# Kernel optimization log

Hardware: AMD Instinct MI355X
Metric: run time of the kernel (lower is better)

Reference implementation:

```python
"""Hybrid bidirectional encoder block (Hymba-style parallel head groups).

One layer: adaLN-modulated RMSNorm -> single combined input projection whose
columns are partitioned between two token mixers that read the same normalised
input:
  A) LongNet dilated sliding-window attention, 16 heads x 64, mixture of
     (window, dilation) = (128,1), (512,4), (2048,16). Each pattern covers 64
     dilated steps per side plus the query itself. The three pattern outputs
     are merged per position and head with weights given by their softmax
     denominators. A shared T5 relative-position bias is added to the logits.
  B) Bidirectional chunked gated linear attention (GLA), 4 heads, dk=128,
     dv=256, low-rank (rank 16) data-dependent key-wise decay. The forward and
     backward scans have separate decay parameters and their outputs are summed.
Each branch output is multiplied by a SiLU gate of its own width (Mamba-style
widening). The branches are concatenated into one output projection, and the
result is added to the residual stream through an adaLN gate. A final RMSNorm
is applied at the end.

Inputs:  x (BATCH, SEQ, D_MODEL) float32, c (BATCH, D_MODEL) float32, weights.
Output:  (BATCH, SEQ, D_MODEL).
"""
import jax, jax.numpy as jnp
from jax import lax
import numpy as np

D_MODEL = 2048
BATCH = 4
SEQ = 8192
DEPTH = 1

D_MIX = D_MODEL
ATT_WIDTH = D_MIX // 2
ATT_HEADS = 16
ATT_HEAD_DIM = ATT_WIDTH // ATT_HEADS
DILATED_PATTERNS = ((128, 1), (512, 4), (2048, 16))
GLA_WIDTH = D_MIX - ATT_WIDTH
GLA_HEADS = 4
GLA_KEY_WIDTH = GLA_WIDTH // 2
GLA_DK = GLA_KEY_WIDTH // GLA_HEADS
GLA_DV = GLA_WIDTH // GLA_HEADS
GLA_GATE_RANK = 16
GLA_GATE_NORM = 16.0
GLA_CHUNK = 64
REL_BUCKETS = 32
REL_MAX_DIST = 1024
EPS = 1e-6
NEG_INF = -1e30

PROJ_SIZES = (ATT_WIDTH, ATT_WIDTH, ATT_WIDTH, ATT_WIDTH,
              GLA_KEY_WIDTH, GLA_KEY_WIDTH, GLA_WIDTH, GLA_WIDTH,
              GLA_GATE_RANK, GLA_GATE_RANK)
PROJ_COLS = int(sum(PROJ_SIZES))
PROJ_SPLITS = [int(s) for s in np.cumsum(PROJ_SIZES)[:-1]]


def rms_norm(x):
    xf = x.astype(jnp.float32)
    return (xf * lax.rsqrt(jnp.mean(xf * xf, axis=-1, keepdims=True) + EPS)).astype(x.dtype)


def t5_bucket_np(rel):
    """Bidirectional T5 bucket of relative distance rel = key_pos - query_pos (static numpy)."""
    nb = REL_BUCKETS // 2
    max_exact = nb // 2
    n = np.abs(rel)
    large = max_exact + (np.log(np.maximum(n, 1) / max_exact)
                         / np.log(REL_MAX_DIST / max_exact) * (nb - max_exact)).astype(np.int32)
    large = np.minimum(large, nb - 1)
    return (np.where(rel > 0, nb, 0) + np.where(n < max_exact, n, large)).astype(np.int32)


def dilated_window_attention(q, k, v, rel_bias, window, dilation):
    """q, k, v: (B, S, H, E). Each query attends to itself and to positions at
    +-dilation*j, j = 1..window/(2*dilation). Keys are gathered by stride via the
    residue-class layout (position = m*dilation + r) and a banded block window.
    Returns output (B, S, H, E) and log-sum-exp of logits (B, S, H)."""
    B, S, H, E = q.shape
    w = window // (2 * dilation)
    L = S // dilation
    nb = -(-L // w)
    Lp = nb * w

    def residue_layout(t, pad_lo, pad_hi):
        t = t.reshape(B, L, dilation, H, E)
        return jnp.pad(t, ((0, 0), (pad_lo, pad_hi), (0, 0), (0, 0), (0, 0)))

    qb = residue_layout(q, 0, Lp - L).reshape(B, nb, w, dilation, H, E)

    def key_windows(t):
        tb = residue_layout(t, w, Lp - L + w).reshape(B, nb + 2, w, dilation, H, E)
        return jnp.concatenate([tb[:, :-2], tb[:, 1:-1], tb[:, 2:]], axis=2)

    kw = key_windows(k)
    vw = key_windows(v)
    s = jnp.einsum('bnqrhe,bnkrhe->bhrnqk', qb, kw).astype(jnp.float32) * (E ** -0.5)

    qi = np.arange(w)[:, None]
    kj = np.arange(3 * w)[None, :]
    step = kj - w - qi
    in_window = np.abs(step) <= w
    bucket = t5_bucket_np(step * dilation)
    kpos = np.arange(nb)[:, None] * w + np.arange(3 * w)[None, :] - w
    key_ok = (kpos >= 0) & (kpos < L)
    mask = in_window[None] & key_ok[:, None, :]

    bias = jnp.transpose(rel_bias[bucket], (2, 0, 1)).astype(jnp.float32)
    s = s + bias[None, :, None, None]
    s = jnp.where(mask, s, NEG_INF)
    m = jnp.max(s, axis=-1, keepdims=True)
    p = jnp.exp(s - m)
    den = jnp.sum(p, axis=-1, keepdims=True)
    o = jnp.einsum('bhrnqk,bnkrhe->bhrnqe', (p / den).astype(v.dtype), vw)
    lse = (m + jnp.log(den))[..., 0]
    o = o.transpose(0, 3, 4, 2, 1, 5).reshape(B, Lp, dilation, H, E)[:, :L].reshape(B, S, H, E)
    lse = lse.transpose(0, 3, 4, 2, 1).reshape(B, Lp, dilation, H)[:, :L].reshape(B, S, H)
    return o, lse


def gla_chunked(q, k, v, log_g):
    """One-direction chunked GLA. q, k, log_g: (B, S, H, dk); v: (B, S, H, dv).
    State S_t = diag(exp(log_g_t)) S_{t-1} + k_t^T v_t, o_t = q_t S_t."""
    B, S, H, dk = q.shape
    dv = v.shape[-1]
    C = GLA_CHUNK
    N = S // C

    def chunks(t):
        return t.reshape(B, N, C, H, t.shape[-1]).transpose(0, 3, 1, 2, 4)

    q, k, v, log_g = chunks(q), chunks(k), chunks(v), chunks(log_g)
    b = jnp.cumsum(log_g.astype(jnp.float32), axis=3)
    b_last = b[:, :, :, -1:]
    qf = q.astype(jnp.float32) * jnp.exp(b) * (dk ** -0.5)
    kf = k.astype(jnp.float32)
    vf = v.astype(jnp.float32)
    causal = np.tril(np.ones((C, C), dtype=bool))
    att = jnp.einsum('bhnid,bhnjd->bhnij', qf, kf * jnp.exp(-b))
    att = jnp.where(causal, att, 0.0)
    o_intra = jnp.einsum('bhnij,bhnjv->bhniv', att, vf)
    kv = jnp.einsum('bhnjd,bhnjv->bhndv', kf * jnp.exp(b_last - b), vf)
    decay = jnp.exp(b_last[:, :, :, 0])

    def step(state, inp):
        kv_n, g_n = inp
        return g_n[..., None] * state + kv_n, state

    init = jnp.zeros((B, H, dk, dv), jnp.float32)
    _, states = lax.scan(step, init, (jnp.moveaxis(kv, 2, 0), jnp.moveaxis(decay, 2, 0)))
    states = jnp.moveaxis(states, 0, 2)
    o = o_intra + jnp.einsum('bhnid,bhndv->bhniv', qf, states)
    return o.transpose(0, 2, 3, 1, 4).reshape(B, S, H, dv).astype(v.dtype)


def setup_inputs(seed: int = 0) -> dict:
    key = jax.random.key(seed)
    ks = jax.random.split(key, 14)
    f32 = jnp.float32
    x = jax.random.normal(ks[0], (BATCH, SEQ, D_MODEL), f32)
    c = jax.random.normal(ks[1], (BATCH, D_MODEL), f32)
    w_cond = jax.random.normal(ks[2], (DEPTH, D_MODEL, 3 * D_MODEL), f32) * (0.5 * D_MODEL ** -0.5)
    b_cond = jax.random.normal(ks[3], (DEPTH, 3 * D_MODEL), f32) * 0.02
    w_in = jax.random.normal(ks[4], (DEPTH, D_MODEL, PROJ_COLS), f32) * (D_MODEL ** -0.5)
    gla_gate_up_fwd = jax.random.normal(ks[5], (DEPTH, GLA_GATE_RANK, GLA_KEY_WIDTH), f32) * (GLA_GATE_RANK ** -0.5)
    gla_gate_bias_fwd = jax.random.normal(ks[6], (DEPTH, GLA_KEY_WIDTH), f32) * 0.01
    gla_gate_up_bwd = jax.random.normal(ks[7], (DEPTH, GLA_GATE_RANK, GLA_KEY_WIDTH), f32) * (GLA_GATE_RANK ** -0.5)
    gla_gate_bias_bwd = jax.random.normal(ks[8], (DEPTH, GLA_KEY_WIDTH), f32) * 0.01
    gla_norm_gain = 1.0 + 0.02 * jax.random.normal(ks[9], (DEPTH, GLA_WIDTH), f32)
    rel_bias = jax.random.normal(ks[10], (REL_BUCKETS, ATT_HEADS), f32) * 0.5
    w_out = jax.random.normal(ks[11], (DEPTH, D_MIX, D_MODEL), f32) * (D_MIX ** -0.5)
    final_gain = 1.0 + 0.02 * jax.random.normal(ks[12], (D_MODEL,), f32)
    return {"x": x, "c": c, "w_cond": w_cond, "b_cond": b_cond, "w_in": w_in,
            "gla_gate_up_fwd": gla_gate_up_fwd, "gla_gate_bias_fwd": gla_gate_bias_fwd,
            "gla_gate_up_bwd": gla_gate_up_bwd, "gla_gate_bias_bwd": gla_gate_bias_bwd,
            "gla_norm_gain": gla_norm_gain, "rel_bias": rel_bias, "w_out": w_out,
            "final_gain": final_gain}


def reference(x, c, w_cond, b_cond, w_in, gla_gate_up_fwd, gla_gate_bias_fwd,
              gla_gate_up_bwd, gla_gate_bias_bwd, gla_norm_gain, rel_bias, w_out, final_gain):
    B, S, _ = x.shape
    for layer in range(DEPTH):
        mod = jax.nn.silu(c) @ w_cond[layer] + b_cond[layer]
        shift, scale, gate = jnp.split(mod, 3, axis=-1)
        h = rms_norm(x) * (1.0 + scale[:, None]) + shift[:, None]

        proj = h @ w_in[layer]
        aq, ak, av, ag, gq, gk, gv, gg, lr_f, lr_b = jnp.split(proj, PROJ_SPLITS, axis=-1)

        hs = (B, S, ATT_HEADS, ATT_HEAD_DIM)
        aq, ak, av = aq.reshape(hs), ak.reshape(hs), av.reshape(hs)
        outs, lses = [], []
        for window, dilation in DILATED_PATTERNS:
            o_p, lse_p = dilated_window_attention(aq, ak, av, rel_bias, window, dilation)
            outs.append(o_p)
            lses.append(lse_p)
        mix_w = jax.nn.softmax(jnp.stack(lses, axis=0), axis=0)
        att = jnp.einsum('pbsh,pbshe->bshe', mix_w.astype(av.dtype), jnp.stack(outs, axis=0))
        a_out = att.reshape(B, S, ATT_WIDTH) * jax.nn.silu(ag)

        ks_ = (B, S, GLA_HEADS, GLA_DK)
        gq, gk = gq.reshape(ks_), gk.reshape(ks_)
        gv = gv.reshape(B, S, GLA_HEADS, GLA_DV)
        log_g_f = (jax.nn.log_sigmoid((lr_f @ gla_gate_up_fwd[layer] + gla_gate_bias_fwd[layer]).astype(jnp.float32))
                   / GLA_GATE_NORM).reshape(ks_)
        log_g_b = (jax.nn.log_sigmoid((lr_b @ gla_gate_up_bwd[layer] + gla_gate_bias_bwd[layer]).astype(jnp.float32))
                   / GLA_GATE_NORM).reshape(ks_)
        o_fwd = gla_chunked(gq, gk, gv, log_g_f)
        o_bwd = jnp.flip(gla_chunked(jnp.flip(gq, 1), jnp.flip(gk, 1), jnp.flip(gv, 1),
                                     jnp.flip(log_g_b, 1)), 1)
        g_o = rms_norm(o_fwd + o_bwd).reshape(B, S, GLA_WIDTH) * gla_norm_gain[layer]
        g_out = g_o * jax.nn.silu(gg)

        y = jnp.concatenate([a_out, g_out], axis=-1) @ w_out[layer]
        x = x + gate[:, None] * y
    return rms_norm(x) * final_gain
```

## Files before the change

kernel.hip:

```cpp
#include <hip/hip_runtime.h>
#include <stdint.h>
#include <cstdio>
#include <type_traits>

typedef unsigned short bf16;
constexpr int BATCH = 4, SEQ = 8192, DM = 2048, T = BATCH * SEQ;
constexpr int NPROJ = 7200, NPAD = 7424;
constexpr float EPS = 1e-6f;
constexpr float LOG2E = 1.4426950408889634f;
constexpr float C2 = 0.125f * LOG2E;
constexpr size_t MiB = 1u << 20;
constexpr size_t WS_CTL = 0, CTL_ZERO_BYTES = 1 * MiB, WS_MOD = 1 * MiB, WS_SSP = 1 * MiB + 512 * 1024  , WS_WINT = 2 * MiB, WS_WOUTT = 32 * MiB,
                 WS_H = 40 * MiB  ,
                 WS_AQ = 168 * MiB, WS_AK = 232 * MiB, WS_AV = 296 * MiB, WS_SAG = 360 * MiB, WS_GQ = 424 * MiB, WS_GK = 456 * MiB, WS_GV = 488 * MiB,
                 WS_SGG = 552 * MiB, WS_LR = 616 * MiB, WS_OP = 620 * MiB  , WS_LSE = 812 * MiB  , WS_OF = 818 * MiB, WS_OB = 882 * MiB,
                 WS_SS = 946 * MiB  , WS_ATT = 950 * MiB  ,
                 WS_Y = WS_AQ  ,
                 WS_END = 986 * MiB;

__device__ __forceinline__ unsigned f2bf(float f) { unsigned u = __builtin_bit_cast(unsigned, f); return (u + 0x7fffu + ((u >> 16) & 1u)) >> 16; }
__device__ __forceinline__ unsigned pk2(float lo, float hi) { typedef float f2_ __attribute__((ext_vector_type(2))); typedef __bf16 b2_ __attribute__((ext_vector_type(2))); f2_ v = {lo, hi}; b2_ b = __builtin_convertvector(v, b2_); return __builtin_bit_cast(unsigned, b); }
__device__ __forceinline__ float bf2f(bf16 h) { return __builtin_bit_cast(float, (unsigned)h << 16); }
__device__ __forceinline__ float silu_f(float x) { return x / (1.f + __expf(-x)); }
__device__ __forceinline__ float log_sigmoid_f(float x) { return fminf(x, 0.f) - log1pf(__expf(-fabsf(x))); }
__device__ __forceinline__ int t5_bucket(int rel) {
    const int n = rel < 0 ? -rel : rel;
    int v;
    if (n < 8) v = n;
    else v = 8 + (n >= 15) + (n >= 27) + (n >= 50) + (n >= 91) + (n >= 166) + (n >= 305) + (n >= 559);
    return (rel > 0 ? 16 : 0) + v;
}
struct ProjOut { bf16 *aq, *ak, *av, *sag, *gq, *gk, *gv, *sgg; float* lr; };
namespace pg8 {
#define PG8_LAS __attribute__((address_space(3)))
typedef unsigned short bf16_t;
typedef short bf16x8 __attribute__((ext_vector_type(8)));
typedef float f32x4 __attribute__((ext_vector_type(4)));
typedef unsigned u32x4 __attribute__((ext_vector_type(4)));
constexpr int BM = 256, BK = 64, HALF = 128, HTB = HALF * BK * 2  , STAGE_BYTES = 8 * HTB, NXCD = 8, WGM = 8;

__host__ __device__ __forceinline__ int lds_byte(int r, int c) { const int st = (r >> 4) * 2 + (c >> 5), rr = r & 15, cc = c & 31, ob = rr * 64 + cc * 2; return st * 1024 + (ob ^ (((ob >> 9) & 1) << 5)); }
__host__ __device__ __forceinline__ void stage_rc(int b, int& R, int& C) { const int st = b / 1024, sb = b % 1024, swz = sb ^ (((sb >> 9) & 1) << 5); R = (st >> 1) * 16 + swz / 64; C = (st & 1) * 32 + (swz % 64) / 2; }
__host__ __device__ __forceinline__ int perm32(int rho) { const int n = rho >> 4, i = rho & 15; return 8 * (i >> 2) + 4 * n + (i & 3); }

struct Unit { int pm, pn; };
struct Gemm { const bf16_t* A; const bf16_t* Bt; int M, N, K; };

struct StaticOrder {
    int nM, nN, nwg, G, c, reps;
    __host__ __device__ void init(int M, int N, int G_, int c_) { nM = M / BM; nN = N / BM; nwg = nM * nN; G = G_; c = c_; reps = 1; }
    __host__ __device__ bool next(int i, Unit& u) const {
        const long L = (long)i * G + c; if (L >= (long)nwg * reps) return false;
        int wgid = (int)(L % nwg); { const int q = nwg / NXCD, r = nwg % NXCD, xcd = wgid % NXCD, off = wgid / NXCD; wgid = (xcd < r ? xcd * (q + 1) : r * (q + 1) + (xcd - r) * q) + off; }
        const int nig = WGM * nN, gid = wgid / nig, fm = gid * WGM, gsz = (nM - fm) < WGM ? (nM - fm) : WGM;
        u.pm = fm + ((wgid % nig) % gsz); u.pn = (wgid % nig) / gsz; return true;
    }
    __device__ __forceinline__ void a_ready(const Unit&) const {}
    __device__ __forceinline__ void done(const Unit&) const {}
};

__device__ __forceinline__ unsigned cvt_pk_bf16(float lo, float hi) { unsigned r; asm volatile("v_cvt_pk_bf16_f32 %0, %1, %2" : "=v"(r) : "v"(lo), "v"(hi)); return r; }
struct EpiProj {
    static constexpr bool PERM = true, AFTER_DRAIN = false;
    ProjOut P;
    __device__ __forceinline__ void operator()(const f32x4 (&acc)[2][2][4][2], const Unit& u, int wr, int wc, int fr, int fq) const {
        const int row0 = u.pm * BM + wr * 64 + fr; const int pn = u.pn;
        if (pn == 28) {
            if (wc == 0) {
#pragma unroll
                for (int ai = 0; ai < 2; ++ai)
#pragma unroll
                    for (int m = 0; m < 4; ++m) { float* rowp = P.lr + (size_t)(row0 + ai * HALF + m * 16) * 32 + 8 * fq;
                        *(f32x4*)(rowp) = acc[ai][0][m][0]; *(f32x4*)(rowp + 4) = acc[ai][0][m][1]; }
            }
            return;
        }
        bf16_t* base; int ld, ct; int act = 0; float sc = 1.f;
        if (pn < 4) { base = P.aq; ld = 1024; ct = pn; sc = C2; }
        else if (pn < 8) { base = P.ak; ld = 1024; ct = pn - 4; }
        else if (pn < 12) { base = P.av; ld = 1024; ct = pn - 8; }
        else if (pn < 16) { base = P.sag; ld = 1024; ct = pn - 12; act = 1; }
        else if (pn < 18) { base = P.gq; ld = 512; ct = pn - 16; }
        else if (pn < 20) { base = P.gk; ld = 512; ct = pn - 18; }
        else if (pn < 24) { base = P.gv; ld = 1024; ct = pn - 20; }
        else { base = P.sgg; ld = 1024; ct = pn - 24; act = 1; }
        const int col0 = ct * BM + wc * 32 + 8 * fq;
#pragma unroll
        for (int ai = 0; ai < 2; ++ai)
#pragma unroll
            for (int m = 0; m < 4; ++m) { bf16_t* rowp = base + (size_t)(row0 + ai * HALF + m * 16) * ld + col0;
#pragma unroll
                for (int bj = 0; bj < 2; ++bj) { f32x4 v0 = acc[ai][bj][m][0], v1 = acc[ai][bj][m][1];
                    if (act) {
#pragma unroll
                        for (int e = 0; e < 4; ++e) { v0[e] = v0[e] * __builtin_amdgcn_rcpf(1.f + __expf(-v0[e])); v1[e] = v1[e] * __builtin_amdgcn_rcpf(1.f + __expf(-v1[e])); } }
                    v0 = v0 * sc; v1 = v1 * sc; u32x4 w; w.x = cvt_pk_bf16(v0[0], v0[1]); w.y = cvt_pk_bf16(v0[2], v0[3]); w.z = cvt_pk_bf16(v1[0], v1[1]); w.w = cvt_pk_bf16(v1[2], v1[3]);
                    __builtin_nontemporal_store(w, (u32x4*)(rowp + bj * HALF)); } }
    }
};
struct EpiY {
    static constexpr bool PERM = true, AFTER_DRAIN = false;
    bf16_t* Y;
    __device__ __forceinline__ void operator()(const f32x4 (&acc)[2][2][4][2], const Unit& u, int wr, int wc, int fr, int fq) const {
        const int row0 = u.pm * BM + wr * 64 + fr, col0 = u.pn * BM + wc * 32 + 8 * fq;
#pragma unroll
        for (int ai = 0; ai < 2; ++ai)
#pragma unroll
            for (int m = 0; m < 4; ++m) { bf16_t* rowp = Y + (size_t)(row0 + ai * HALF + m * 16) * DM + col0;
#pragma unroll
                for (int bj = 0; bj < 2; ++bj) { const f32x4 v0 = acc[ai][bj][m][0], v1 = acc[ai][bj][m][1];
                    u32x4 w; w.x = cvt_pk_bf16(v0[0], v0[1]); w.y = cvt_pk_bf16(v0[2], v0[3]); w.z = cvt_pk_bf16(v1[0], v1[1]); w.w = cvt_pk_bf16(v1[2], v1[3]);
                    *(u32x4*)(rowp + bj * HALF) = w; } }
    }
};
template <class Epi, class Sched, bool ALIGN_EPI = false, bool SP2 = false>
__device__ __forceinline__ void gemm_phase(PG8_LAS unsigned char* lds, const Gemm g, const Sched& S, const Epi& E) {
    const int tid = threadIdx.x, wid = __builtin_amdgcn_readfirstlane(tid >> 6), lane = tid & 63, wr = wid >> 2, wc = wid & 3, fr = lane & 15, fq = lane >> 4;
    const int K = g.K, nt = K / BK;
    unsigned voffA[2], voffB[2];
#pragma unroll
    for (int i = 0; i < 2; ++i) { int R, C; stage_rc(tid * 16 + i * 8192, R, C); const int Rb = Epi::PERM ? ((R & ~31) + perm32(R & 31)) : R;
        voffA[i] = (unsigned)(R * K + C) * 2u; voffB[i] = (unsigned)(Rb * K + C) * 2u; }
    const size_t kstep = (size_t)(BK * 2);
    const size_t hstep = (size_t)HALF * K * 2;
    const size_t tstep = 2 * hstep;
    const unsigned ldsw = (unsigned)wid * 1024u;
    const int aoff = lds_byte(wr * 64 + fr, fq * 8), boff = lds_byte(wc * 32 + fr, fq * 8);
#define PG8_SA(b, h) (((b) * 2 + (h)) * HTB)
#define PG8_SB(b, h) ((4 + (b) * 2 + (h)) * HTB)
#define PG8_STAGE(bufoff, gbase, voff) do { _Pragma("unroll") for (int _i = 0; _i < 2; ++_i) \
        __builtin_amdgcn_global_load_lds((const unsigned*)((const char*)(gbase) + (voff)[_i]), (PG8_LAS unsigned*)(lds + (bufoff) + ldsw + _i * 8192), 16, 0, 0); } while (0)
#define PG8_LDA(dst, b, h) do { _Pragma("unroll") for (int m = 0; m < 4; ++m) _Pragma("unroll") for (int k = 0; k < 2; ++k) dst[m][k] = *(const PG8_LAS bf16x8*)(lds + PG8_SA(b, h) + aoff + m * 2048 + k * 1024); } while (0)
#define PG8_LDB(dst, b, h) do { _Pragma("unroll") for (int n = 0; n < 2; ++n) _Pragma("unroll") for (int k = 0; k < 2; ++k) dst[n][k] = *(const PG8_LAS bf16x8*)(lds + PG8_SB(b, h) + boff + n * 2048 + k * 1024); } while (0)
#define PG8_MMA(ai, bj, At, Bt) do { __builtin_amdgcn_s_setprio(1); _Pragma("unroll") for (int m = 0; m < 4; ++m) _Pragma("unroll") for (int n = 0; n < 2; ++n) _Pragma("unroll") for (int k = 0; k < 2; ++k) \
        acc[ai][bj][m][n] = __builtin_amdgcn_mfma_f32_16x16x32_bf16(Bt[n][k], At[m][k], acc[ai][bj][m][n], 0, 0, 0); __builtin_amdgcn_s_setprio(0); } while (0)
#define PG8_WAIT_V(n) asm volatile("s_waitcnt vmcnt(" #n ")" ::: "memory")
#define PG8_WAIT_L(n) asm volatile("s_waitcnt lgkmcnt(" #n ")" ::: "memory")
#define PG8_BAR __builtin_amdgcn_s_barrier()
#define PG8_SCHED __builtin_amdgcn_sched_barrier(0)
    Unit cur, nxt; int ui = 0;
    if (!S.next(0, cur)) return;
    f32x4 acc[2][2][4][2];
#pragma unroll
    for (int a = 0; a < 2; ++a)
#pragma unroll
        for (int b = 0; b < 2; ++b)
#pragma unroll
            for (int m = 0; m < 4; ++m)
#pragma unroll
                for (int n = 0; n < 2; ++n) acc[a][b][m][n] = (f32x4){0.f, 0.f, 0.f, 0.f};
    bf16x8 At[4][2], B0[2][2], B1[2][2];
    const char* cA = (const char*)g.A + (size_t)cur.pm * tstep; const char* cB = (const char*)g.Bt + (size_t)cur.pn * tstep;
    S.a_ready(cur);
    if constexpr (SP2) {
        PG8_STAGE(PG8_SB(0, 0), cB, voffB); PG8_STAGE(PG8_SB(0, 1), cB + hstep, voffB); PG8_STAGE(PG8_SA(0, 0), cA, voffA); PG8_STAGE(PG8_SA(0, 1), cA + hstep, voffA);
        if (wr == 1) PG8_BAR;
        PG8_WAIT_V(2); PG8_BAR;
        PG8_STAGE(PG8_SB(1, 0), cB + kstep, voffB); PG8_STAGE(PG8_SA(1, 0), cA + kstep, voffA); PG8_STAGE(PG8_SB(1, 1), cB + hstep + kstep, voffB);
        PG8_WAIT_V(6); PG8_BAR;
    } else {
        PG8_STAGE(PG8_SB(0, 0), cB, voffB); PG8_STAGE(PG8_SA(0, 0), cA, voffA); PG8_STAGE(PG8_SB(0, 1), cB + hstep, voffB); PG8_STAGE(PG8_SA(0, 1), cA + hstep, voffA);
        if (wr == 1) PG8_BAR;
        PG8_WAIT_V(4); PG8_BAR;
        PG8_STAGE(PG8_SB(1, 0), cB + kstep, voffB); PG8_STAGE(PG8_SA(1, 0), cA + kstep, voffA); PG8_STAGE(PG8_SB(1, 1), cB + hstep + kstep, voffB);
        PG8_WAIT_V(6); PG8_BAR;
    }
    for (;;) {
        const bool has_next = S.next(ui + 1, nxt);
        const char* nA = has_next ? (const char*)g.A + (size_t)nxt.pm * tstep : cA; const char* nB = has_next ? (const char*)g.Bt + (size_t)nxt.pn * tstep : cB;
        for (int t = 0; t < nt; t += 2) {
            const bool last = (t == nt - 2);
            const char* a1 = cA + (size_t)(t + 1) * kstep;
            const char* a2 = last ? nA : cA + (size_t)(t + 2) * kstep; const char* b2 = last ? nB : cB + (size_t)(t + 2) * kstep;
            const char* a3 = a2 + kstep; const char* b3 = b2 + kstep;
            if (last && has_next) S.a_ready(nxt);
            if constexpr (SP2) {
            PG8_LDB(B0, 0, 0); PG8_LDB(B1, 0, 1); PG8_SCHED; PG8_LDA(At, 0, 0); PG8_STAGE(PG8_SA(1, 1), a1 + hstep, voffA);
            PG8_WAIT_V(8); PG8_WAIT_L(0); PG8_BAR; PG8_MMA(0, 0, At, B0); PG8_MMA(0, 1, At, B1); PG8_BAR; PG8_SCHED;
            PG8_LDA(At, 0, 1); PG8_STAGE(PG8_SB(0, 0), b2, voffB); PG8_STAGE(PG8_SB(0, 1), b2 + hstep, voffB); PG8_STAGE(PG8_SA(0, 0), a2, voffA);
            PG8_WAIT_V(8); PG8_WAIT_L(0); PG8_BAR; PG8_MMA(1, 0, At, B0); PG8_MMA(1, 1, At, B1); PG8_BAR; PG8_SCHED;
            PG8_LDB(B0, 1, 0); PG8_LDB(B1, 1, 1); PG8_SCHED; PG8_LDA(At, 1, 0); PG8_STAGE(PG8_SA(0, 1), a2 + hstep, voffA);
            PG8_WAIT_V(8); PG8_WAIT_L(0); PG8_BAR; PG8_MMA(0, 0, At, B0); PG8_MMA(0, 1, At, B1); PG8_BAR; PG8_SCHED;
            PG8_LDA(At, 1, 1); PG8_STAGE(PG8_SB(1, 0), b3, voffB); PG8_STAGE(PG8_SB(1, 1), b3 + hstep, voffB); PG8_STAGE(PG8_SA(1, 0), a3, voffA);
            PG8_WAIT_V(8); PG8_WAIT_L(0); PG8_BAR; PG8_MMA(1, 0, At, B0); PG8_MMA(1, 1, At, B1); PG8_BAR; PG8_SCHED;
            } else {
            PG8_LDB(B0, 0, 0); PG8_SCHED; PG8_LDA(At, 0, 0); PG8_STAGE(PG8_SA(1, 1), a1 + hstep, voffA);
            PG8_WAIT_L(8); PG8_BAR; PG8_WAIT_L(0); PG8_MMA(0, 0, At, B0); PG8_BAR; PG8_SCHED;
            PG8_LDB(B1, 0, 1); PG8_STAGE(PG8_SB(0, 0), b2, voffB);
            PG8_BAR; PG8_WAIT_L(0); PG8_MMA(0, 1, At, B1); PG8_BAR;
            PG8_LDA(At, 0, 1); PG8_STAGE(PG8_SA(0, 0), a2, voffA);
            PG8_BAR; PG8_WAIT_L(0); PG8_MMA(1, 0, At, B0); PG8_BAR; PG8_SCHED;
            PG8_STAGE(PG8_SB(0, 1), b2 + hstep, voffB);
            PG8_WAIT_V(6); PG8_BAR; PG8_MMA(1, 1, At, B1); PG8_BAR;
            PG8_LDB(B0, 1, 0); PG8_SCHED; PG8_LDA(At, 1, 0); PG8_STAGE(PG8_SA(0, 1), a2 + hstep, voffA);
            PG8_WAIT_L(8); PG8_BAR; PG8_WAIT_L(0); PG8_MMA(0, 0, At, B0); PG8_BAR; PG8_SCHED;
            PG8_LDB(B1, 1, 1); PG8_STAGE(PG8_SB(1, 0), b3, voffB);
            PG8_BAR; PG8_WAIT_L(0); PG8_MMA(0, 1, At, B1); PG8_BAR;
            PG8_LDA(At, 1, 1); PG8_STAGE(PG8_SA(1, 0), a3, voffA);
            PG8_BAR; PG8_WAIT_L(0); PG8_MMA(1, 0, At, B0); PG8_BAR; PG8_SCHED;
            PG8_STAGE(PG8_SB(1, 1), b3 + hstep, voffB);
            PG8_WAIT_V(6); PG8_BAR; PG8_MMA(1, 1, At, B1); PG8_BAR;
            }
        }
        if constexpr (ALIGN_EPI) { if (wr == 0) PG8_BAR; }
        if constexpr (!Epi::AFTER_DRAIN) { E(acc, cur, wr, wc, fr, fq); S.done(cur); }
        if (!has_next) break;
#pragma unroll
        for (int a = 0; a < 2; ++a)
#pragma unroll
            for (int b = 0; b < 2; ++b)
#pragma unroll
                for (int m = 0; m < 4; ++m)
#pragma unroll
                    for (int n = 0; n < 2; ++n) acc[a][b][m][n] = (f32x4){0.f, 0.f, 0.f, 0.f};
        cur = nxt; cA = nA; cB = nB; ++ui;
        if constexpr (ALIGN_EPI) { if (wr == 1) PG8_BAR; }
    }
    PG8_WAIT_V(0);
    if constexpr (!ALIGN_EPI) { if (wr == 0) PG8_BAR; }
    PG8_BAR;
    if constexpr (Epi::AFTER_DRAIN) { E.fused(acc, cur, wr, wc, fr, fq, lds, wid, lane); S.done(cur); }
#undef PG8_SA
#undef PG8_SB
#undef PG8_STAGE
#undef PG8_LDA
#undef PG8_LDB
#undef PG8_MMA
#undef PG8_WAIT_V
#undef PG8_WAIT_L
#undef PG8_BAR
#undef PG8_SCHED
}
}
constexpr int NWAVES = 8;
constexpr int RING_OFF = 0, RING_BYTES = 153600;
constexpr int LDSCTL_OFF = RING_BYTES, MISC_OFF = LDSCTL_OFF + 320;
constexpr int LDS_BYTES = 154624;
constexpr int CW_TMO = 0, CW_CODE = 1, CW_BAR = 4096;
#define GAS __attribute__((address_space(1)))
#define LAS __attribute__((address_space(3)))
typedef unsigned v4u __attribute__((ext_vector_type(4)));
typedef unsigned v2u __attribute__((ext_vector_type(2)));
typedef float f32x4 __attribute__((ext_vector_type(4)));
typedef float f32x16 __attribute__((ext_vector_type(16)));
typedef short bf16x8 __attribute__((ext_vector_type(8)));
typedef short s16x4 __attribute__((ext_vector_type(4)));
typedef GAS unsigned gu32;
typedef GAS unsigned long long gu64;
#define RLX_AGENT __ATOMIC_RELAXED, __HIP_MEMORY_SCOPE_AGENT
#define LDS_WAIT() asm volatile("s_waitcnt lgkmcnt(0)" ::: "memory")
#define VM_WAIT() asm volatile("s_waitcnt vmcnt(0)" ::: "memory")
__device__ __forceinline__ void glds16(const void* gsrc, unsigned lds_dst) { unsigned keep; const unsigned dst = (unsigned)__builtin_amdgcn_readfirstlane((int)lds_dst);
    asm volatile("s_mov_b32 %0, m0\n\ts_mov_b32 m0, %2\n\ts_nop 0\n\tglobal_load_lds_dwordx4 %1, off\n\ts_mov_b32 m0, %0" : "=&s"(keep) : "v"(gsrc), "s"(dst) : "memory"); }
template <bool NT = false> __device__ __forceinline__ void glds16s(const void* sbase, unsigned voff, unsigned lds_dst) { unsigned keep; const unsigned dst = (unsigned)__builtin_amdgcn_readfirstlane((int)lds_dst);
    const unsigned long long b = (unsigned long long)sbase; const unsigned blo = (unsigned)__builtin_amdgcn_readfirstlane((int)(unsigned)b), bhi = (unsigned)__builtin_amdgcn_readfirstlane((int)(unsigned)(b >> 32));
    const unsigned long long bs = ((unsigned long long)bhi << 32) | blo;
    if constexpr (NT) asm volatile("s_mov_b32 %0, m0\n\ts_mov_b32 m0, %3\n\ts_nop 0\n\tglobal_load_lds_dwordx4 %1, %2 nt\n\ts_mov_b32 m0, %0" : "=&s"(keep) : "v"(voff), "s"(bs), "s"(dst) : "memory");
    else              asm volatile("s_mov_b32 %0, m0\n\ts_mov_b32 m0, %3\n\ts_nop 0\n\tglobal_load_lds_dwordx4 %1, %2\n\ts_mov_b32 m0, %0" : "=&s"(keep) : "v"(voff), "s"(bs), "s"(dst) : "memory"); }
#define XB_TMO      128
#define XB_XCNT(j)  (256  + 64 * (j))
#define XB_XSUB(j)  (1280 + 64 * (j))
#define XB_XGEN(j)  (2304 + 64 * (j))
#define XB_TOP      3328
#define XB_TOPGEN   3392
#define XCD_BAR_WORDS 3456
#define XB_SPIN_CAP (1u << 18)

__device__ __forceinline__ unsigned xb_ld(unsigned* p)              { return __hip_atomic_load(p, __ATOMIC_RELAXED, __HIP_MEMORY_SCOPE_AGENT); }
__device__ __forceinline__ unsigned xb_add(unsigned* p, unsigned v) { return __hip_atomic_fetch_add(p, v, __ATOMIC_RELAXED, __HIP_MEMORY_SCOPE_AGENT); }
__device__ __forceinline__ unsigned xb_xcc_id() { return (unsigned)__builtin_amdgcn_s_getreg((3 << 11) | 20) & 0xFu; }
#define XB_SPIN(cond, bar) do { unsigned _sp = 0; while (cond) { __builtin_amdgcn_s_sleep(1); \
    if ((++_sp & 255u) == 0u) { if (xb_ld(&(bar)[XB_TMO])) break; if (_sp > XB_SPIN_CAP) { atomicAdd(&(bar)[XB_TMO], 1u); break; } } } } while (0)

struct XcdBarrier {
    unsigned* bar; unsigned x;
    volatile LAS unsigned* st;
};

__device__ __forceinline__ XcdBarrier xcd_barrier_post(unsigned* bar, volatile LAS unsigned* st) {
    XcdBarrier b; b.bar = bar; b.x = xb_xcc_id(); b.st = st;
    if (threadIdx.x == 0) (void)xb_add(&bar[XB_XCNT(b.x)], 1u);
    return b;
}
__device__ __forceinline__ void xcd_barrier_complete(unsigned* bar, unsigned x, unsigned& nloc, unsigned& nx) {
    const unsigned G = gridDim.x * gridDim.y * gridDim.z;
    unsigned sum, cnt, mine, sp = 0u;
    for (;;) {
        sum = 0u; cnt = 0u; mine = 0u;
#pragma unroll
        for (unsigned j = 0; j < 16; ++j) { const unsigned c = xb_ld(&bar[XB_XCNT(j)]); sum += c; cnt += (c > 0u) ? 1u : 0u; mine = (j == x) ? c : mine; }
        if (sum == G) break;
        __builtin_amdgcn_s_sleep(1);
        if ((++sp & 255u) == 0u) { if (xb_ld(&bar[XB_TMO])) break; if (sp > XB_SPIN_CAP) { atomicAdd(&bar[XB_TMO], 1u); break; } }
    }
    nloc = mine > 0u ? mine : 1u; nx = cnt > 0u ? cnt : 1u;
}

__device__ __forceinline__ void xcd_barrier(const XcdBarrier& b) {
    asm volatile("s_waitcnt vmcnt(0)" ::: "memory");
    __syncthreads();
    if (threadIdx.x == 0) {
        unsigned* bar = b.bar;
        __builtin_amdgcn_s_waitcnt(0);
        unsigned nloc = b.st[0], nx = b.st[1];
        if (nloc == 0u) { xcd_barrier_complete(bar, b.x, nloc, nx); b.st[0] = nloc; b.st[1] = nx; }
        const unsigned old = xb_add(&bar[XB_XSUB(b.x)], 1u);
        const unsigned gen = old / nloc;
        if (old + 1u == (gen + 1u) * nloc) {
            __builtin_amdgcn_fence(__ATOMIC_RELEASE, "agent");
            asm volatile("s_waitcnt vmcnt(0)" ::: "memory");
            const unsigned og = xb_add(&bar[XB_TOP], 1u);
            const unsigned tg = og / nx;
            if (og + 1u == (tg + 1u) * nx) xb_add(&bar[XB_TOPGEN], 1u);
            else XB_SPIN(xb_ld(&bar[XB_TOPGEN]) == tg, bar);
            __builtin_amdgcn_fence(__ATOMIC_ACQUIRE, "agent");
            xb_add(&bar[XB_XGEN(b.x)], 1u);
            asm volatile("s_waitcnt vmcnt(0)" ::: "memory");
        } else {
            XB_SPIN(xb_ld(&bar[XB_XGEN(b.x)]) == gen, bar);
            __builtin_amdgcn_fence(__ATOMIC_ACQUIRE, "agent");
            asm volatile("s_waitcnt vmcnt(0)" ::: "memory");
        }
    }
    __syncthreads();
}

struct Args { const float* in[13]; float* out; unsigned char* ws; int ph_lo, ph_hi, li, dup_phase, dup_reps, dup_sub; };
struct Frame {
    LAS unsigned char* lds; volatile LAS unsigned* MISC; gu32* ctl;
    int tid, lane, wave, vcu, G;
};
__device__ __forceinline__ float wave_sum(float v) {
#pragma unroll
    for (int o = 1; o < 64; o <<= 1) v += __shfl_xor(v, o);
    return v;
}
__device__ __forceinline__ void p0_transpose_item(const float* W, int K, int N, bf16* WT, LAS float* scr, int item, int lane) {
    const int nblk = N / 32, kb = item / nblk, nb = item % nblk, k0 = 64 * kb, n0 = 32 * nb;
#pragma unroll 8
    for (int i = 0; i < 32; ++i) { const int kk = 2 * i + (lane >> 5); scr[kk * 33 + (lane & 31)] = __builtin_nontemporal_load(W + (size_t)(k0 + kk) * N + n0 + (lane & 31)); }
    LDS_WAIT(); asm volatile("" ::: "memory");
    const int c = lane & 7;
#pragma unroll
    for (int j = 0; j < 4; ++j) { const int n = (lane >> 3) + 8 * j; const LAS float* s = scr + (8 * c) * 33 + n;
        v4u o; o.x = pk2(s[0 * 33], s[1 * 33]); o.y = pk2(s[2 * 33], s[3 * 33]); o.z = pk2(s[4 * 33], s[5 * 33]); o.w = pk2(s[6 * 33], s[7 * 33]);
        *(GAS v4u*)(WT + (size_t)(n0 + n) * K + k0 + 8 * c) = o; }
    LDS_WAIT(); asm volatile("" ::: "memory");
}
__device__ __forceinline__ void p0_mod(Frame& F, const Args& a) {
    const float* c = a.in[1]; const float* w_cond = a.in[2]; const float* b_cond = a.in[3];
    float* mod = (float*)(a.ws + WS_MOD);
    if (F.vcu < 192) {
        LAS float* sc = (LAS float*)(F.lds);
        LAS float* red = (LAS float*)(F.lds + 32768);
        for (int i = F.tid; i < 4 * DM; i += NWAVES * 64) sc[i] = silu_f(c[i]);
        __syncthreads();
        const int cg = F.lane & 7, kr = F.lane >> 3, n0 = 32 * F.vcu + 4 * cg;
        f32x4 acc[4];
#pragma unroll
        for (int b = 0; b < 4; ++b) acc[b] = (f32x4){0.f, 0.f, 0.f, 0.f};
#pragma unroll 8
        for (int it = 0; it < 32; ++it) { const int k = 256 * F.wave + 8 * it + kr;
            const f32x4 w = __builtin_nontemporal_load((const GAS f32x4*)(w_cond + (size_t)k * (3 * DM) + n0));
#pragma unroll
            for (int b = 0; b < 4; ++b) acc[b] += w * sc[b * DM + k]; }
#pragma unroll
        for (int b = 0; b < 4; ++b)
#pragma unroll
            for (int e = 0; e < 4; ++e) { float v = acc[b][e]; v += __shfl_xor(v, 8); v += __shfl_xor(v, 16); v += __shfl_xor(v, 32); acc[b][e] = v; }
        if (kr == 0) {
#pragma unroll
            for (int b = 0; b < 4; ++b) *(LAS f32x4*)(red + (F.wave * 4 + b) * 32 + 4 * cg) = acc[b]; }
        __syncthreads();
        if (F.tid < 128) { const int b = F.tid >> 5, col = F.tid & 31; float s = b_cond[32 * F.vcu + col];
#pragma unroll
            for (int w = 0; w < 8; ++w) s += red[(w * 4 + b) * 32 + col];
            mod[b * 3 * DM + 32 * F.vcu + col] = s; }
        __syncthreads();
    }
}
__device__ __forceinline__ void p1_weights(Frame& F, const Args& a) {
    LAS float* scr = (LAS float*)(F.lds + RING_OFF + F.wave * 16384);
    const int gw = F.vcu * NWAVES + F.wave, NGW = F.G * NWAVES;
    bf16* wint = (bf16*)(a.ws + WS_WINT); bf16* woutt = (bf16*)(a.ws + WS_WOUTT);
    constexpr int I_IN = (DM / 64) * (NPROJ / 32), I_OUT = (DM / 64) * (DM / 32);
    for (int it = gw; it < I_IN + I_OUT; it += NGW) {
        if (it < I_IN) p0_transpose_item(a.in[4], DM, NPROJ, wint, scr, it, F.lane);
        else p0_transpose_item(a.in[11], DM, DM, woutt, scr, it - I_IN, F.lane);
    }
}
__device__ __forceinline__ void p1_h(Frame& F, const Args& a) {
    const float* x = a.in[0]; const float* mod = (const float*)(a.ws + WS_MOD); bf16* h = (bf16*)(a.ws + WS_H);
    const int gw = F.vcu * NWAVES + F.wave, NGW = F.G * NWAVES;
    for (int blk = gw; blk < T / 16; blk += NGW) {
        const int b = (blk * 16) / SEQ;
        const GAS f32x4* shp = (const GAS f32x4*)(mod + b * 3 * DM) + F.lane; const GAS f32x4* scp = (const GAS f32x4*)(mod + b * 3 * DM + DM) + F.lane;
        f32x4 sh[8], sc[8];
#pragma unroll
        for (int j = 0; j < 8; ++j) { sh[j] = shp[64 * j]; sc[j] = scp[64 * j] + 1.0f; }
        for (int r = 0; r < 16; ++r) { const int m = blk * 16 + r;
            const GAS f32x4* xr = (const GAS f32x4*)(x + (size_t)m * DM) + F.lane;
            f32x4 v[8]; float s = 0.f;
#pragma unroll
            for (int j = 0; j < 8; ++j) { v[j] = __builtin_nontemporal_load(xr + 64 * j); s += (v[j].x * v[j].x + v[j].y * v[j].y) + (v[j].z * v[j].z + v[j].w * v[j].w); }
            const float rs = rsqrtf(wave_sum(s) * (1.f / DM) + EPS);
            GAS unsigned long long* o8 = (GAS unsigned long long*)(h + (size_t)m * DM) + F.lane;
#pragma unroll
            for (int j = 0; j < 8; ++j) { const f32x4 o = v[j] * rs * sc[j] + sh[j];
                o8[64 * j] = (unsigned long long)pk2(o.x, o.y) | ((unsigned long long)pk2(o.z, o.w) << 32); } }
    }
}
__device__ __forceinline__ void lr_tail(Frame& F, const Args& a) {
    const bf16* h = (const bf16*)(a.ws + WS_H); const unsigned char* wl = a.ws + WS_WINT + (size_t)7168 * DM * 2; float* lr = (float*)(a.ws + WS_LR);
    constexpr int WROW = 4096 + 32;
    for (int i = F.tid; i < 32 * 256; i += NWAVES * 64) { const int r = i >> 8, c = i & 255; *(LAS v4u*)(F.lds + r * WROW + c * 16) = *(const GAS v4u*)(wl + (size_t)r * 4096 + c * 16); }
    __syncthreads();
    const int gw = F.vcu * NWAVES + F.wave, NGW = F.G * NWAVES, li = F.lane & 15, g = F.lane >> 4;
    const LAS unsigned char* bp0 = F.lds + li * WROW + g * 16; const LAS unsigned char* bp1 = bp0 + 16 * WROW;
    for (int rb = gw; rb < T / 16; rb += NGW) {
        const bf16* ap = h + (size_t)(rb * 16 + li) * DM + 8 * g;
        f32x4 c0 = (f32x4){0.f, 0.f, 0.f, 0.f}, c1 = c0;
        bf16x8 avA[16], avB[16];
#define LRLOAD(D, kb) do { _Pragma("unroll") for (int i_ = 0; i_ < 16; ++i_) D[i_] = __builtin_nontemporal_load((const GAS bf16x8*)(ap + 32 * (16 * (kb) + i_))); } while (0)
#define LRMMA(D, kb) do { _Pragma("unroll") for (int i_ = 0; i_ < 16; ++i_) { const bf16x8 b0_ = *(const LAS bf16x8*)(bp0 + 64 * (16 * (kb) + i_)), b1_ = *(const LAS bf16x8*)(bp1 + 64 * (16 * (kb) + i_)); \
            c0 = __builtin_amdgcn_mfma_f32_16x16x32_bf16(D[i_], b0_, c0, 0, 0, 0); c1 = __builtin_amdgcn_mfma_f32_16x16x32_bf16(D[i_], b1_, c1, 0, 0, 0); } } while (0)
        LRLOAD(avA, 0); __builtin_amdgcn_sched_barrier(0); LRLOAD(avB, 1); __builtin_amdgcn_sched_barrier(0); LRMMA(avA, 0); __builtin_amdgcn_sched_barrier(0);
        LRLOAD(avA, 2); __builtin_amdgcn_sched_barrier(0); LRMMA(avB, 1); __builtin_amdgcn_sched_barrier(0); LRLOAD(avB, 3); __builtin_amdgcn_sched_barrier(0);
        LRMMA(avA, 2); __builtin_amdgcn_sched_barrier(0); LRMMA(avB, 3); __builtin_amdgcn_sched_barrier(0);
#undef LRLOAD
#undef LRMMA
#pragma unroll
        for (int rg = 0; rg < 4; ++rg) { float* o = lr + (size_t)(rb * 16 + 4 * g + rg) * 32 + li; o[0] = c0[rg]; o[16] = c1[rg]; }
    }
    __syncthreads();
}
__device__ __forceinline__ void unpack8(const v4u w, float (&f)[8]) {
    f[0] = __builtin_bit_cast(float, w.x << 16); f[1] = __builtin_bit_cast(float, w.x & 0xffff0000u); f[2] = __builtin_bit_cast(float, w.y << 16); f[3] = __builtin_bit_cast(float, w.y & 0xffff0000u);
    f[4] = __builtin_bit_cast(float, w.z << 16); f[5] = __builtin_bit_cast(float, w.z & 0xffff0000u); f[6] = __builtin_bit_cast(float, w.w << 16); f[7] = __builtin_bit_cast(float, w.w & 0xffff0000u);
}
__device__ __forceinline__ v4u pack8(const float (&f)[8]) { v4u w; w.x = pk2(f[0], f[1]); w.y = pk2(f[2], f[3]); w.z = pk2(f[4], f[5]); w.w = pk2(f[6], f[7]); return w; }
__device__ __forceinline__ void p5_combine(Frame& F, const Args& a) {
    const bf16* op = (const bf16*)(a.ws + WS_OP); const float* lse = (const float*)(a.ws + WS_LSE); const bf16* sag = (const bf16*)(a.ws + WS_SAG);
    const bf16* of = (const bf16*)(a.ws + WS_OF); const bf16* ob = (const bf16*)(a.ws + WS_OB); const bf16* sgg = (const bf16*)(a.ws + WS_SGG); const float* gain = a.in[9];
    bf16* cat = (bf16*)(a.ws + WS_H);
    const int gw = F.vcu * NWAVES + F.wave, NGW = F.G * NWAVES, lane = F.lane;
    float gn[16];
#pragma unroll
    for (int j = 0; j < 4; ++j) { const f32x4 g = *(const GAS f32x4*)(gain + 16 * lane + 4 * j); gn[4 * j] = g.x; gn[4 * j + 1] = g.y; gn[4 * j + 2] = g.z; gn[4 * j + 3] = g.w; }
    for (int t = gw; t < T; t += NGW) {
        const size_t e = (size_t)t * 1024 + 16 * lane; const int hh = lane >> 2;
        const float l0 = __builtin_nontemporal_load(lse + (size_t)t * 16 + hh), l1 = __builtin_nontemporal_load(lse + (size_t)T * 16 + (size_t)t * 16 + hh), l2 = __builtin_nontemporal_load(lse + (size_t)2 * T * 16 + (size_t)t * 16 + hh);
        const float mx = fmaxf(l0, fmaxf(l1, l2)); float w0 = exp2f(l0 - mx), w1 = exp2f(l1 - mx), w2 = exp2f(l2 - mx); const float wi = 1.f / (w0 + w1 + w2); w0 *= wi; w1 *= wi; w2 *= wi;
#pragma unroll
        for (int hf = 0; hf < 2; ++hf) { float p0[8], p1[8], p2[8], g[8], o[8];
            unpack8(__builtin_nontemporal_load((const GAS v4u*)(op + e + 8 * hf)), p0); unpack8(__builtin_nontemporal_load((const GAS v4u*)(op + (size_t)T * 1024 + e + 8 * hf)), p1); unpack8(__builtin_nontemporal_load((const GAS v4u*)(op + (size_t)2 * T * 1024 + e + 8 * hf)), p2);
            unpack8(__builtin_nontemporal_load((const GAS v4u*)(sag + e + 8 * hf)), g);
#pragma unroll
            for (int i = 0; i < 8; ++i) o[i] = (w0 * p0[i] + w1 * p1[i] + w2 * p2[i]) * g[i];
            *(GAS v4u*)(cat + (size_t)t * 2048 + 16 * lane + 8 * hf) = pack8(o); }
        float xv[16], ss = 0.f;
#pragma unroll
        for (int hf = 0; hf < 2; ++hf) { float f[8], b[8]; unpack8(__builtin_nontemporal_load((const GAS v4u*)(of + e + 8 * hf)), f); unpack8(__builtin_nontemporal_load((const GAS v4u*)(ob + e + 8 * hf)), b);
#pragma unroll
            for (int i = 0; i < 8; ++i) { xv[8 * hf + i] = f[i] + b[i]; ss += xv[8 * hf + i] * xv[8 * hf + i]; } }
        ss += __shfl_xor(ss, 1); ss += __shfl_xor(ss, 2); ss += __shfl_xor(ss, 4); ss += __shfl_xor(ss, 8);
        const float r = rsqrtf(ss * (1.f / 256.f) + EPS);
#pragma unroll
        for (int hf = 0; hf < 2; ++hf) { float g[8], o[8]; unpack8(__builtin_nontemporal_load((const GAS v4u*)(sgg + e + 8 * hf)), g);
#pragma unroll
            for (int i = 0; i < 8; ++i) o[i] = xv[8 * hf + i] * r * gn[8 * hf + i] * g[i];
            *(GAS v4u*)(cat + (size_t)t * 2048 + 1024 + 16 * lane + 8 * hf) = pack8(o); }
    }
}
__device__ __forceinline__ void p7_final(Frame& F, const Args& a) {
    float* out = a.out; const float* x = a.in[0]; const float* fg = a.in[12]; const float* mod = (const float*)(a.ws + WS_MOD); const bf16* Y = (const bf16*)(a.ws + WS_Y);
    const int gw = F.vcu * NWAVES + F.wave, NGW = F.G * NWAVES;
    f32x4 g[8];
#pragma unroll
    for (int j = 0; j < 8; ++j) g[j] = *((const GAS f32x4*)fg + F.lane + 64 * j);
    for (int blk = gw; blk < T / 16; blk += NGW) {
        const int b = (blk * 16) / SEQ;
        f32x4 gt[8];
#pragma unroll
        for (int j = 0; j < 8; ++j) gt[j] = *((const GAS f32x4*)(mod + b * 3 * DM + 2 * DM) + F.lane + 64 * j);
        for (int r = 0; r < 16; ++r) { const int m = blk * 16 + r;
            const GAS f32x4* xr = (const GAS f32x4*)(x + (size_t)m * DM) + F.lane; const GAS v2u* yr = (const GAS v2u*)(Y + (size_t)m * DM) + F.lane;
            f32x4 v[8]; float s = 0.f;
#pragma unroll
            for (int j = 0; j < 8; ++j) { const f32x4 xv = __builtin_nontemporal_load(xr + 64 * j); const v2u yw = __builtin_nontemporal_load(yr + 64 * j);
                const f32x4 yv = (f32x4){__builtin_bit_cast(float, yw.x << 16), __builtin_bit_cast(float, yw.x & 0xffff0000u), __builtin_bit_cast(float, yw.y << 16), __builtin_bit_cast(float, yw.y & 0xffff0000u)};
                v[j] = xv + gt[j] * yv; s += (v[j].x * v[j].x + v[j].y * v[j].y) + (v[j].z * v[j].z + v[j].w * v[j].w); }
            const float rs = rsqrtf(wave_sum(s) * (1.f / DM) + EPS);
            GAS f32x4* orow = (GAS f32x4*)(out + (size_t)m * DM) + F.lane;
#pragma unroll
            for (int j = 0; j < 8; ++j) orow[64 * j] = v[j] * rs * g[j]; }
    }
}

namespace att {
constexpr int KCH = 384 * 16, VDH = 384 * 64, K_OFF = 0, V_OFF = 8 * KCH, VBUF = 2 * VDH, BIAS_OFF = V_OFF + 2 * VBUF, BCOPY = 832, RB_OFF = BIAS_OFF + 4 * BCOPY, ATT_LDS = RB_OFF + 2048;
static_assert(ATT_LDS <= RING_BYTES && (V_OFF % 1024) == 0 && (BIAS_OFF % 16) == 0, "attention LDS map");
constexpr int NUNITS = BATCH * 16 * 3 * 32;
__device__ __forceinline__ int crow(int r, int hi) { return (r & 3) + 8 * (r >> 2) + 4 * hi; }
typedef short v4i16_t __attribute__((ext_vector_type(4)));
__device__ __forceinline__ s16x4 vtr(const LAS unsigned char* p) { return __builtin_bit_cast(s16x4, __builtin_amdgcn_ds_read_tr16_b64_v4i16((LAS v4i16_t*)p)); }
__device__ __forceinline__ unsigned cvtpk(float lo, float hi) { typedef float f2 __attribute__((ext_vector_type(2))); typedef __bf16 b2 __attribute__((ext_vector_type(2))); f2 v = {lo, hi}; b2 b = __builtin_convertvector(v, b2); return __builtin_bit_cast(unsigned, b); }
#define ATT_BAR() asm volatile("s_waitcnt lgkmcnt(0)\n\ts_barrier" ::: "memory")

struct UnitGeo { int b, h, p, d, r, L, m0; unsigned rowb; size_t base; };
__device__ __forceinline__ UnitGeo decode(int uid) {
    UnitGeo u; const int bh = uid / 96, w96 = uid % 96, rs = w96 & 31; u.p = w96 >> 5; u.b = bh >> 4; u.h = bh & 15;
    u.d = (u.p == 0) ? 1 : (u.p == 1 ? 4 : 16);
    u.r = (u.p == 0) ? 0 : (u.p == 1 ? (rs >> 3) : (rs >> 1)); const int seg = (u.p == 0) ? rs : (u.p == 1 ? (rs & 7) : (rs & 1));
    u.L = SEQ / u.d; u.m0 = seg * 256; u.rowb = (unsigned)u.d * 2048u; u.base = ((size_t)u.b * SEQ + u.r) * 2048 + u.h * 128; return u;
}
__device__ __forceinline__ void dma_k(const Args& a, const UnitGeo& u, LAS unsigned char* lds, int wid, int lane) {
    const unsigned char* Kb = a.ws + WS_AK + u.base + (lane >> 3) * 16; const unsigned rowb = u.rowb;
#pragma unroll
    for (int j = 0; j < 6; ++j) { const int blk = wid + 8 * j; int m = u.m0 - 64 + 8 * blk + (lane & 7); m = m < 0 ? 0 : (m > u.L - 1 ? u.L - 1 : m);
        glds16(Kb + (size_t)m * rowb, (unsigned)(size_t)lds + K_OFF + blk * 1024); }
}
__device__ __forceinline__ void dma_v(const Args& a, const UnitGeo& u, LAS unsigned char* lds, int vbuf, int wid, int lane) {
    const unsigned char* Vb = a.ws + WS_AV + u.base + (lane >> 5) * 64 + (lane & 3) * 16; const unsigned rowb = u.rowb;
#pragma unroll
    for (int j = 0; j < 6; ++j) { const int blk = wid + 8 * j; int m = u.m0 - 64 + 8 * blk + ((lane >> 2) & 7); m = m < 0 ? 0 : (m > u.L - 1 ? u.L - 1 : m);
        glds16(Vb + (size_t)m * rowb, (unsigned)(size_t)lds + V_OFF + vbuf * VBUF + blk * 1024); }
}
__device__ __forceinline__ void load_q(bf16x8 (&q)[4], const Args& a, const UnitGeo& u, int wid, int r32, int hi) {
    const unsigned char* Qb = a.ws + WS_AQ + u.base + (size_t)(u.m0 + 32 * wid + r32) * u.rowb + hi * 16;
    asm volatile("global_load_dwordx4 %0, %1, off" : "=&v"(q[0]) : "v"(Qb) : "memory");
    asm volatile("global_load_dwordx4 %0, %1, off offset:32" : "=&v"(q[1]) : "v"(Qb) : "memory");
    asm volatile("global_load_dwordx4 %0, %1, off offset:64" : "=&v"(q[2]) : "v"(Qb) : "memory");
    asm volatile("global_load_dwordx4 %0, %1, off offset:96" : "=&v"(q[3]) : "v"(Qb) : "memory");
}
__device__ __forceinline__ void write_bias(const Args& a, const UnitGeo& u, LAS unsigned char* lds, int tid) {
    for (int e = tid; e < 4 * 192; e += 512) { const int s = e / 192, i = e % 192, sp = i + s - 95;
        *(LAS float*)(lds + BIAS_OFF + s * BCOPY + i * 4) = (sp >= -64 && sp <= 64) ? ((const LAS float*)(lds + RB_OFF))[t5_bucket(sp * u.d) * 16 + u.h] : -1e30f; }
}
#define DECODE(x) decode(unit_of(x))
__device__ __forceinline__ UnitGeo decode_p(int uid, bool contig) { UnitGeo u = decode(uid); if (contig) { u.rowb = 128u; u.base = (size_t)(uid / 96) * SEQ * 128 + (size_t)((uid % 96) >> 5) * 16 * 2048; } return u; }
__device__ __forceinline__ void attn_phase(Frame& F, const Args& a, int c, int ncu, const int knobs = 0) {
    const bool nodma = knobs & 1, nomath = knobs & 2, nostore = knobs & 4, noq = knobs & 16;
    if (c < 0 || c >= ncu) return;
    const bool coop = (ncu == 192);
    const int per = coop ? 32 : (NUNITS + ncu - 1) / ncu, u0 = coop ? 0 : c * per, u1 = coop ? 32 : ((u0 + per < NUNITS) ? u0 + per : NUNITS);
    if (u0 >= u1) return;
    const int cx = c / 24, cj = c % 24;
    auto unit_of = [&](int i) -> int { return coop ? ((8 * cx + (i >> 2)) * 96 + cj + 24 * (i & 3)) : i; };
    LAS unsigned char* lds = F.lds;
    const int tid = F.tid, lane = F.lane, wid = F.wave, r32 = lane & 31, hi = lane >> 5;
    UnitGeo cur = DECODE(u0);
    __builtin_amdgcn_s_waitcnt(0);
    asm volatile("s_waitcnt vmcnt(0) lgkmcnt(0)\n\ts_barrier" ::: "memory");
    ((LAS float*)(lds + RB_OFF))[tid] = a.in[10][tid] * LOG2E;
    asm volatile("s_waitcnt vmcnt(0) lgkmcnt(0)\n\ts_barrier" ::: "memory");
    dma_k(a, cur, lds, wid, lane); dma_v(a, cur, lds, 0, wid, lane); write_bias(a, cur, lds, tid);
    bf16x8 qr[4]; load_q(qr, a, cur, wid, r32, hi);
    int vb = 0;
    float* pl = nullptr; float plv = 0.f; GAS unsigned char* po = nullptr; size_t postep = 0; v4u pov[4] = {};
    const int e31 = 31 - r32;
    const LAS unsigned char* bias_b = lds + BIAS_OFF + (e31 & 3) * BCOPY + ((e31 >> 2) + hi) * 16;
    const LAS unsigned char* kb0 = lds + K_OFF + (4 * wid + (r32 >> 3)) * 1024 + hi * 128 + (r32 & 7) * 16;
    for (int uid = u0; uid < u1; ++uid) {
        asm volatile("s_waitcnt vmcnt(0) lgkmcnt(0)\n\ts_barrier" : "+v"(qr[0]), "+v"(qr[1]), "+v"(qr[2]), "+v"(qr[3]) :: "memory");
        if (uid != u0 && !nostore) {
            if (hi == 0) *pl = plv;
#pragma unroll
            for (int i = 0; i < 4; ++i) *(GAS v4u*)(po + i * postep) = pov[i]; }
        const bool has_next = uid + 1 < u1; UnitGeo nxt = cur;
        if (has_next) { nxt = DECODE(uid + 1); if (!nodma) dma_v(a, nxt, lds, vb ^ 1, wid, lane); }
        const int b = cur.b, h = cur.h, d = cur.d, r = cur.r, L = cur.L, m0 = cur.m0;
        {
        f32x16 pS[5];
#define SB() __builtin_amdgcn_sched_barrier(0)
#define LOADKB(KF, kb) do { _Pragma("unroll") for (int k_ = 0; k_ < 4; ++k_) { const f32x4 t_ = *(const LAS f32x4*)(bias_b + 32 * k_ + 128 * (kb)); pS[kb][4 * k_] = t_.x; pS[kb][4 * k_ + 1] = t_.y; pS[kb][4 * k_ + 2] = t_.z; pS[kb][4 * k_ + 3] = t_.w; } \
                            _Pragma("unroll") for (int d_ = 0; d_ < 4; ++d_) KF[d_] = *(const LAS bf16x8*)(kb0 + d_ * 256 + (kb) * 4096); } while (0)
#define MMAKB(KF, kb) do { _Pragma("unroll") for (int d_ = 0; d_ < 4; ++d_) pS[kb] = __builtin_amdgcn_mfma_f32_32x32x16_bf16(KF[d_], qr[d_], pS[kb], 0, 0, 0); } while (0)
        { bf16x8 ka[4], kc[4];
          LOADKB(ka, 0); SB(); LOADKB(kc, 1); SB(); MMAKB(ka, 0); SB(); LOADKB(ka, 2); SB(); MMAKB(kc, 1); SB(); LOADKB(kc, 3); SB(); MMAKB(ka, 2); SB(); LOADKB(ka, 4); SB(); MMAKB(kc, 3); SB(); MMAKB(ka, 4); SB(); }
#undef LOADKB
#undef MMAKB
        {
        ATT_BAR();
        if (has_next) { if (!nodma) dma_k(a, nxt, lds, wid, lane); if (nxt.p != cur.p || nxt.h != cur.h) write_bias(a, nxt, lds, tid); if (!noq) load_q(qr, a, nxt, wid, r32, hi); }
        }
        const int mb = m0 - 64 + 32 * wid;
        if (mb < 0 || mb + 160 > L) {
            const int mbl = mb + 4 * hi;
#pragma unroll
            for (int kb = 0; kb < 5; ++kb)
#pragma unroll
                for (int rg = 0; rg < 16; ++rg) { const int kr0 = 32 * kb + crow(rg, 0); pS[kb][rg] = ((unsigned)(mbl + kr0) < (unsigned)L) ? pS[kb][rg] : -1e30f; }
        }
        float mx = -1e30f;
#pragma unroll
        for (int kb = 0; kb < 5; ++kb)
#pragma unroll
            for (int rg = 0; rg < 16; rg += 2) mx = fmaxf(fmaxf(mx, pS[kb][rg]), pS[kb][rg + 1]);
        mx = fmaxf(mx, __shfl_xor(mx, 32));
        float l = 0.f;
#pragma unroll
        for (int kb = 0; kb < 5; ++kb)
#pragma unroll
            for (int rg = 0; rg < 16; ++rg) { const float e = __builtin_amdgcn_exp2f(pS[kb][rg] - mx); pS[kb][rg] = e; l += e; }
        l += __shfl_xor(l, 32);
        f32x16 o[2];
        o[0] = (f32x16){0.f, 0.f, 0.f, 0.f, 0.f, 0.f, 0.f, 0.f, 0.f, 0.f, 0.f, 0.f, 0.f, 0.f, 0.f, 0.f}; o[1] = o[0];
        const LAS unsigned char* vb0 = lds + V_OFF + vb * VBUF + (4 * wid) * 1024 + (4 * hi + ((lane & 15) >> 2)) * 64 + ((lane >> 4) & 1) * 32 + (lane & 3) * 8;
#define LOADV(VF, kb) do { _Pragma("unroll") for (int s_ = 0; s_ < 2; ++s_) _Pragma("unroll") for (int d_ = 0; d_ < 2; ++d_) { \
            const s16x4 lo_ = vtr(vb0 + d_ * 512 + (2 * (kb) + s_) * 2048), hh_ = vtr(vb0 + d_ * 512 + (2 * (kb) + s_) * 2048 + 1024); \
            VF[s_ * 2 + d_] = (bf16x8){lo_[0], lo_[1], lo_[2], lo_[3], hh_[0], hh_[1], hh_[2], hh_[3]}; } } while (0)
#define MMAV(VF, kb) do { _Pragma("unroll") for (int s_ = 0; s_ < 2; ++s_) { v4u pw_; pw_.x = cvtpk(pS[kb][8 * s_ + 0], pS[kb][8 * s_ + 1]); pw_.y = cvtpk(pS[kb][8 * s_ + 2], pS[kb][8 * s_ + 3]); \
            pw_.z = cvtpk(pS[kb][8 * s_ + 4], pS[kb][8 * s_ + 5]); pw_.w = cvtpk(pS[kb][8 * s_ + 6], pS[kb][8 * s_ + 7]); const bf16x8 pa_ = __builtin_bit_cast(bf16x8, pw_); \
            _Pragma("unroll") for (int d_ = 0; d_ < 2; ++d_) o[d_] = __builtin_amdgcn_mfma_f32_32x32x16_bf16(VF[s_ * 2 + d_], pa_, o[d_], 0, 0, 0); } } while (0)
        { bf16x8 va[4], vc[4];
          LOADV(va, 0); SB(); LOADV(vc, 1); SB(); MMAV(va, 0); SB(); LOADV(va, 2); SB(); MMAV(vc, 1); SB(); LOADV(vc, 3); SB(); MMAV(va, 2); SB(); LOADV(va, 4); SB(); MMAV(vc, 3); SB(); MMAV(va, 4); SB(); }
#undef LOADV
#undef MMAV
#undef SB
        const float li = 1.f / l;
        const size_t tq = (size_t)b * SEQ + (size_t)(m0 + 32 * wid + r32) * d + r;
        {
        pl = (float*)(a.ws + WS_LSE) + (size_t)cur.p * T * 16 + tq * 16 + h; plv = mx + __builtin_amdgcn_logf(l);
        ATT_BAR();
        LAS unsigned char* stg = lds + V_OFF + vb * VBUF + wid * (32 * 144);
#pragma unroll
        for (int d0 = 0; d0 < 2; ++d0)
#pragma unroll
            for (int k = 0; k < 4; ++k)
                *(LAS v2u*)(stg + r32 * 144 + (32 * d0 + 8 * k + 4 * hi) * 2) = (v2u){cvtpk(o[d0][4 * k] * li, o[d0][4 * k + 1] * li), cvtpk(o[d0][4 * k + 2] * li, o[d0][4 * k + 3] * li)};
        LDS_WAIT();
        { const int row = lane >> 3, ch = lane & 7;
          po = (GAS unsigned char*)(a.ws + WS_OP) + ((size_t)cur.p * T + (size_t)b * SEQ + (size_t)(m0 + 32 * wid + row) * d + r) * 2048 + h * 128 + ch * 16; postep = (size_t)8 * d * 2048;
#pragma unroll
          for (int i = 0; i < 4; ++i) pov[i] = *(const LAS v4u*)(stg + (row + 8 * i) * 144 + ch * 16); }
        LDS_WAIT();
        }
        }
        vb ^= 1; cur = nxt;
    }
    { if (hi == 0) *pl = plv;
#pragma unroll
        for (int i = 0; i < 4; ++i) *(GAS v4u*)(po + i * postep) = pov[i]; }
    asm volatile("s_waitcnt vmcnt(0) lgkmcnt(0)\n\ts_barrier" ::: "memory");
}
#undef ATT_BAR
}
namespace gla {
constexpr int PACK_QK = 32768, PACK_ATT = 9216;
constexpr float DKS = 0.08838834764831845f;
__device__ __forceinline__ unsigned cvtpk(float lo, float hi) { typedef float f2 __attribute__((ext_vector_type(2))); typedef __bf16 b2 __attribute__((ext_vector_type(2))); f2 v = {lo, hi}; b2 b = __builtin_convertvector(v, b2); return __builtin_bit_cast(unsigned, b); }
__device__ __forceinline__ int idx32(int g, int jj) { return 16 * (jj >> 2) + 4 * g + (jj & 3); }
__device__ __forceinline__ float fexp(float x) { return __builtin_amdgcn_exp2f(x * LOG2E); }
__device__ __forceinline__ float logsig16(float x) { return (fminf(x, 0.f) - __builtin_amdgcn_logf(1.f + fexp(-fabsf(x))) * 0.6931471805599453f) * (1.f / 16.f); }
typedef short v4i16_t __attribute__((ext_vector_type(4)));
__device__ __forceinline__ s16x4 vtr(const LAS unsigned char* p) { return __builtin_bit_cast(s16x4, __builtin_amdgcn_ds_read_tr16_b64_v4i16((LAS v4i16_t*)p)); }
constexpr int ROWB = 272  , GROW = 136  ;
constexpr int LRROW = 36  ;
constexpr int L_QT = 0, L_KT = 64 * ROWB, L_LR = 2 * 64 * ROWB, L_G = L_LR + 64 * LRROW * 4, L_GT = L_G + 2 * 64 * GROW * 4, L_TOT = L_GT + 4096, L_KBM = L_TOT + 1024  , L_PREP_END = L_KBM + 32768;
static_assert(L_PREP_END <= RING_BYTES, "prep LDS map");

__device__ __forceinline__ void prep_unit(Frame& F, const Args& a, int uid, const int knobs = 0) {
    const int b = uid >> 9, h = (uid >> 7) & 3, n = uid & 127; const size_t t0 = (size_t)b * SEQ + 64 * n;
    const bf16* gq = (const bf16*)(a.ws + WS_GQ); const bf16* gk = (const bf16*)(a.ws + WS_GK); const float* lr = (const float*)(a.ws + WS_LR);
    LAS unsigned char* lds = F.lds; const int tid = F.tid, lane = F.lane, wid = F.wave;
    float upb[2][4], bsv[2];
#pragma unroll
    for (int dir = 0; dir < 2; ++dir) { const float* up = a.in[dir ? 7 : 5] + h * 128 + 16 * wid + (lane & 15); bsv[dir] = a.in[dir ? 8 : 6][h * 128 + 16 * wid + (lane & 15)];
#pragma unroll
        for (int ks = 0; ks < 4; ++ks) upb[dir][ks] = up[(4 * ks + (lane >> 4)) * 512]; }
#pragma unroll
    for (int i = 0; i < 2; ++i) { const int pid = tid + 512 * i, row = pid >> 4, c16 = pid & 15; const size_t off = (t0 + row) * 512 + h * 128 + c16 * 8;
        *(LAS v4u*)(lds + L_QT + row * ROWB + c16 * 16) = __builtin_nontemporal_load((const GAS v4u*)(gq + off)); *(LAS v4u*)(lds + L_KT + row * ROWB + c16 * 16) = __builtin_nontemporal_load((const GAS v4u*)(gk + off)); }
    { const int row = tid >> 3, c16 = tid & 7; *(LAS v4u*)(lds + L_LR + row * (LRROW * 4) + c16 * 16) = __builtin_nontemporal_load((const GAS v4u*)(lr + (t0 + row) * 32 + c16 * 4)); }
    __syncthreads();
    LAS float* G = (LAS float*)(lds + L_G); LAS float* TOT = (LAS float*)(lds + L_TOT); const LAS float* LR = (const LAS float*)(lds + L_LR);
    if (!(knobs & 1)) { const int li2 = lane & 15, g2 = lane >> 4, c = 16 * wid + li2;
#pragma unroll
      for (int dir = 0; dir < 2; ++dir) { f32x4 gl[4];
#pragma unroll
          for (int mt = 0; mt < 4; ++mt) { f32x4 acc = (f32x4){0.f, 0.f, 0.f, 0.f};
#pragma unroll
              for (int ks = 0; ks < 4; ++ks) acc = __builtin_amdgcn_mfma_f32_16x16x4f32(LR[(16 * mt + li2) * LRROW + dir * 16 + 4 * ks + g2], upb[dir][ks], acc, 0, 0, 0);
#pragma unroll
              for (int rg = 0; rg < 4; ++rg) gl[mt][rg] = logsig16(acc[rg] + bsv[dir]); }
          float off = 0.f;
#pragma unroll
          for (int m2 = 0; m2 < 4; ++m2) { const int mt = dir ? 3 - m2 : m2; f32x4 p; float t;
              if (!dir) { p[0] = gl[mt][0]; p[1] = p[0] + gl[mt][1]; p[2] = p[1] + gl[mt][2]; p[3] = p[2] + gl[mt][3]; t = p[3]; }
              else      { p[3] = gl[mt][3]; p[2] = p[3] + gl[mt][2]; p[1] = p[2] + gl[mt][1]; p[0] = p[1] + gl[mt][0]; t = p[0]; }
              float sc = t, u;
              if (!dir) { u = __shfl_up(sc, 16); if (g2 >= 1) sc += u; u = __shfl_up(sc, 32); if (g2 >= 2) sc += u; }
              else      { u = __shfl_down(sc, 16); if (g2 <= 2) sc += u; u = __shfl_down(sc, 32); if (g2 <= 1) sc += u; }
              const float add = sc - t + off;
#pragma unroll
              for (int rg = 0; rg < 4; ++rg) G[(dir * 64 + 16 * mt + 4 * g2 + rg) * GROW + c] = p[rg] + add;
              off += __shfl(sc, (dir ? 0 : 48) + li2); }
          if (g2 == 0) TOT[dir * 128 + c] = off; } }
    __syncthreads();
    if (knobs & 2) { __syncthreads(); return; }
    const int dir = wid >> 2, it = wid & 3, li = lane & 15, g = lane >> 4;
    const int cid = ((b * 4 + h) * 2 + dir) * 128 + n;
    unsigned char* qk_pack = a.ws + WS_H + (size_t)cid * PACK_QK; unsigned char* att_pack = a.ws + WS_ATT + (size_t)cid * PACK_ATT;
    const LAS float* Gd = G + dir * 64 * GROW;
    auto frag = [&](int tile_off, int row, int ks, float sgn, float mul) -> bf16x8 {
        float v[8];
#pragma unroll
        for (int hf = 0; hf < 2; ++hf) { const int c = 32 * ks + 16 * hf + 4 * g;
            const v2u xw = *(const LAS v2u*)(lds + tile_off + row * ROWB + c * 2); const f32x4 bb = *(const LAS f32x4*)(Gd + row * GROW + c);
            v[4 * hf + 0] = __builtin_bit_cast(float, xw.x << 16) * fexp(sgn * bb.x) * mul; v[4 * hf + 1] = __builtin_bit_cast(float, xw.x & 0xffff0000u) * fexp(sgn * bb.y) * mul;
            v[4 * hf + 2] = __builtin_bit_cast(float, xw.y << 16) * fexp(sgn * bb.z) * mul; v[4 * hf + 3] = __builtin_bit_cast(float, xw.y & 0xffff0000u) * fexp(sgn * bb.w) * mul; }
        v4u w; w.x = cvtpk(v[0], v[1]); w.y = cvtpk(v[2], v[3]); w.z = cvtpk(v[4], v[5]); w.w = cvtpk(v[6], v[7]); return __builtin_bit_cast(bf16x8, w); };
    bf16x8 qf[4];
#pragma unroll
    for (int ks = 0; ks < 4; ++ks) { qf[ks] = frag(L_QT, 16 * it + li, ks, 1.f, DKS); __builtin_nontemporal_store((v4u)(__builtin_bit_cast(v4u, qf[ks])), (GAS v4u*)(qk_pack + ((it * 4 + ks) * 64 + lane) * 16)); }
#pragma unroll
    for (int ks = 0; ks < 4; ++ks) *(LAS v4u*)(lds + L_KBM + (((dir * 4 + it) * 4 + ks) * 64 + lane) * 16) = __builtin_bit_cast(v4u, frag(L_KT, 16 * it + li, ks, -1.f, 1.f));
    __syncthreads();
    f32x4 at[4];
#pragma unroll
    for (int jt = 0; jt < 4; ++jt) { at[jt] = (f32x4){0.f, 0.f, 0.f, 0.f};
#pragma unroll
        for (int ks = 0; ks < 4; ++ks) { const bf16x8 kf = *(const LAS bf16x8*)(lds + L_KBM + (((dir * 4 + jt) * 4 + ks) * 64 + lane) * 16); at[jt] = __builtin_amdgcn_mfma_f32_16x16x32_bf16(kf, qf[ks], at[jt], 0, 0, 0); }
#pragma unroll
        for (int rg = 0; rg < 4; ++rg) { const int j = 16 * jt + 4 * g + rg, i = 16 * it + li; const bool keep = dir ? (j >= i) : (j <= i); at[jt][rg] = keep ? at[jt][rg] : 0.f; } }
#pragma unroll
    for (int ks2 = 0; ks2 < 2; ++ks2) { v4u w; w.x = cvtpk(at[2 * ks2][0], at[2 * ks2][1]); w.y = cvtpk(at[2 * ks2][2], at[2 * ks2][3]); w.z = cvtpk(at[2 * ks2 + 1][0], at[2 * ks2 + 1][1]); w.w = cvtpk(at[2 * ks2 + 1][2], at[2 * ks2 + 1][3]);
        __builtin_nontemporal_store((v4u)(w), (GAS v4u*)(att_pack + ((it * 2 + ks2) * 64 + lane) * 16)); }
#pragma unroll
    for (int q2 = 0; q2 < 4; ++q2) { const int ct = 2 * it + (q2 >> 1), ks2 = q2 & 1, c = 16 * ct + li; const float te = TOT[dir * 128 + c]; float v[8];
#pragma unroll
        for (int jj = 0; jj < 8; ++jj) { const int j = 32 * ks2 + idx32(g, jj); const float kx = bf2f(*(const LAS bf16*)(lds + L_KT + j * ROWB + c * 2)); v[jj] = kx * fexp(te - Gd[j * GROW + c]); }
        v4u w; w.x = cvtpk(v[0], v[1]); w.y = cvtpk(v[2], v[3]); w.z = cvtpk(v[4], v[5]); w.w = cvtpk(v[6], v[7]);
        __builtin_nontemporal_store((v4u)(w), (GAS v4u*)(qk_pack + 16384 + ((ct * 2 + ks2) * 64 + lane) * 16)); }
    if (tid < 256) { const int d2 = tid >> 7, c = tid & 127; *(float*)(a.ws + WS_ATT + (size_t)(((b * 4 + h) * 2 + d2) * 128 + n) * PACK_ATT + 8192 + c * 4) = fexp(TOT[d2 * 128 + c]); }
    __syncthreads();
}
__device__ __forceinline__ void prep_phase(Frame& F, const Args& a, int set, int c, int ncu, const int knobs = 0) {
    for (int u = c; u < 1024; u += ncu) { const int nn = u & 63, n = set == 0 ? (nn < 32 ? nn : 64 + nn) : 32 + nn; prep_unit(F, a, ((u >> 6) << 7) | n, knobs); }
}

constexpr int S_ATT = 0, S_DEC = 8192, S_QK = 9216, S_V = 9216 + 32768, S_BUF = S_V + 16384;
constexpr int S_O = 2 * S_BUF, OROW = 272, S_OT = 64 * OROW;
static_assert(S_O + 2 * S_OT <= RING_BYTES && (S_BUF % 1024) == 0, "scan LDS map");
template <class MidFn> __device__ __forceinline__ void scan_unit(Frame& F, const Args& a, int su, const MidFn& mid, const int knobs = 0) {
    const bool nodma = knobs & 1, nomath = knobs & 2, nostore = knobs & 4;
    const int bh = su >> 2, dir = (su >> 1) & 1, half = su & 1, b = bh >> 2, h = bh & 3;
    const int cid0 = ((b * 4 + h) * 2 + dir) * 128;
    LAS unsigned char* lds = F.lds; const int tid = F.tid, lane = F.lane, wid = F.wave, li = lane & 15, g = lane >> 4;
    const unsigned char* gvb = a.ws + WS_GV + (size_t)b * SEQ * 2048 + h * 512 + half * 256;
    unsigned char* ob = a.ws + (dir ? WS_OB : WS_OF) + (size_t)b * SEQ * 2048 + h * 512 + half * 256 + (size_t)(tid >> 4) * 2048 + (tid & 15) * 16;
    const int ow = (16 * wid + 4 * g) * 2 + li * OROW;
    const unsigned lds0 = (unsigned)(size_t)lds;
    int pk[8]; unsigned pvo[8], plo[8];
#pragma unroll
    for (int j = 0; j < 8; ++j) { const int p = wid + 8 * j;
        if (p < 9) { pk[j] = 0; pvo[j] = p * 1024 + lane * 16; plo[j] = S_ATT + p * 1024; }
        else if (p < 41) { pk[j] = 1; pvo[j] = (p - 9) * 1024 + lane * 16; plo[j] = S_QK + (p - 9) * 1024; }
        else if (p < 57) { const int pv = p - 41, row = 4 * pv + (lane >> 4), c = (lane & 15) ^ (2 * (row & 7)); pk[j] = 2; pvo[j] = row * 2048 + c * 16; plo[j] = S_V + pv * 1024; }
        else { pk[j] = 3; pvo[j] = 0; plo[j] = 0; } }
    auto issue = [&](int n, int bufoff) {
        const int cid = cid0 + n; const unsigned char* b0 = a.ws + WS_ATT + (size_t)cid * PACK_ATT; const unsigned char* b1 = a.ws + WS_H + (size_t)cid * PACK_QK; const unsigned char* b2 = gvb + (size_t)(64 * n) * 2048;
#pragma unroll
        for (int j = 0; j < 8; ++j) { if (pk[j] == 2) glds16s<true>(b2, pvo[j], lds0 + bufoff + plo[j]);
            else if (pk[j] != 3) glds16s<false>(pk[j] == 0 ? b0 : b1, pvo[j], lds0 + bufoff + plo[j]); }
    };
    f32x4 S[8];
#pragma unroll
    for (int ct = 0; ct < 8; ++ct) S[ct] = (f32x4){0.f, 0.f, 0.f, 0.f};
    const int vq = li >> 2, vp = li & 3;
    const int voff = (4 * g + vq) * 256 + (((2 * wid + (vp >> 1)) ^ (2 * ((4 * (g & 1) + vq)))) * 16) + 8 * (vp & 1);
    __builtin_amdgcn_s_waitcnt(0);
    auto step = [&](int s, int sb, int se) __attribute__((always_inline)) {
        const int n = dir ? 127 - s : s; const int bufoff = (s & 1) * S_BUF;
        if (!nostore && s > sb) { unsigned char* op = ob + (size_t)(64 * (dir ? n + 1 : n - 1)) * 2048; const LAS unsigned char* ot = lds + S_O + ((s - 1) & 1) * S_OT + (tid >> 4) * OROW + (tid & 15) * 16;
#pragma unroll
          for (int p = 0; p < 2; ++p) *(GAS v4u*)(op + (size_t)(32 * p) * 2048) = *(const LAS v4u*)(ot + 32 * p * OROW); }
        if (s + 1 < se && !nodma) issue(dir ? 126 - s : s + 1, S_BUF - bufoff);
        const LAS unsigned char* B = lds + bufoff;
        if (!nomath) {
        bf16x8 vf[2];
#pragma unroll
        for (int ks2 = 0; ks2 < 2; ++ks2) { const s16x4 lo = vtr(B + S_V + voff + ks2 * 8192), hh = vtr(B + S_V + voff + ks2 * 8192 + 4096); vf[ks2] = (bf16x8){lo[0], lo[1], lo[2], lo[3], hh[0], hh[1], hh[2], hh[3]}; }
        bf16x8 sf[4];
#pragma unroll
        for (int ks = 0; ks < 4; ++ks) { v4u w; w.x = cvtpk(S[2 * ks][0], S[2 * ks][1]); w.y = cvtpk(S[2 * ks][2], S[2 * ks][3]); w.z = cvtpk(S[2 * ks + 1][0], S[2 * ks + 1][1]); w.w = cvtpk(S[2 * ks + 1][2], S[2 * ks + 1][3]); sf[ks] = __builtin_bit_cast(bf16x8, w); }
#define SB() __builtin_amdgcn_sched_barrier(0)
#define LOADO(D, mt) do { _Pragma("unroll") for (int k_ = 0; k_ < 4; ++k_) D[k_] = *(const LAS bf16x8*)(B + S_QK + (((mt) * 4 + k_) * 64 + lane) * 16); \
                          _Pragma("unroll") for (int k_ = 0; k_ < 2; ++k_) D[4 + k_] = *(const LAS bf16x8*)(B + S_ATT + (((mt) * 2 + k_) * 64 + lane) * 16); } while (0)
#define MMAO(D, mt) do { f32x4 o_ = (f32x4){0.f, 0.f, 0.f, 0.f}; _Pragma("unroll") for (int k_ = 0; k_ < 4; ++k_) o_ = __builtin_amdgcn_mfma_f32_16x16x32_bf16(sf[k_], D[k_], o_, 0, 0, 0); \
                         _Pragma("unroll") for (int k_ = 0; k_ < 2; ++k_) o_ = __builtin_amdgcn_mfma_f32_16x16x32_bf16(vf[k_], D[4 + k_], o_, 0, 0, 0); *(LAS v2u*)(otile + (16 * (mt)) * OROW) = (v2u){cvtpk(o_[0], o_[1]), cvtpk(o_[2], o_[3])}; } while (0)
#define LOADS(D, V, c2) do { _Pragma("unroll") for (int k_ = 0; k_ < 4; ++k_) D[k_] = *(const LAS bf16x8*)(B + S_QK + 16384 + (((c2) * 4 + k_) * 64 + lane) * 16); \
                             V[0] = *(const LAS f32x4*)(B + S_DEC + (32 * (c2) + 4 * g) * 4); V[1] = *(const LAS f32x4*)(B + S_DEC + (32 * (c2) + 16 + 4 * g) * 4); } while (0)
#define MMAS(D, V, c2) do { _Pragma("unroll") for (int t_ = 0; t_ < 2; ++t_) { S[2 * (c2) + t_] = S[2 * (c2) + t_] * V[t_]; \
                            _Pragma("unroll") for (int k_ = 0; k_ < 2; ++k_) S[2 * (c2) + t_] = __builtin_amdgcn_mfma_f32_16x16x32_bf16(D[2 * t_ + k_], vf[k_], S[2 * (c2) + t_], 0, 0, 0); } } while (0)
        LAS unsigned char* otile = lds + S_O + (s & 1) * S_OT + ow;
        bf16x8 fa[6], fb[6]; f32x4 da[2], db[2];
        LOADO(fa, 0); SB(); LOADO(fb, 1); SB(); MMAO(fa, 0); SB(); LOADO(fa, 2); SB(); MMAO(fb, 1); SB(); LOADO(fb, 3); SB(); MMAO(fa, 2); SB();
        LOADS(fa, da, 0); SB(); MMAO(fb, 3); SB(); LOADS(fb, db, 1); SB(); MMAS(fa, da, 0); SB(); LOADS(fa, da, 2); SB(); MMAS(fb, db, 1); SB(); LOADS(fb, db, 3); SB(); MMAS(fa, da, 2); SB(); MMAS(fb, db, 3); SB();
#undef LOADO
#undef MMAO
#undef LOADS
#undef MMAS
#undef SB
        }
        asm volatile("s_waitcnt vmcnt(0) lgkmcnt(0)\n\ts_barrier" ::: "memory");
    };
    for (int seg = 0; seg < 2; ++seg) { const int sb = seg ? 32 : 0, se = seg ? 128 : 32;
        asm volatile("s_waitcnt vmcnt(0) lgkmcnt(0)\n\ts_barrier" ::: "memory");
        issue(dir ? 127 - sb : sb, (sb & 1) * S_BUF);
        asm volatile("s_waitcnt vmcnt(0) lgkmcnt(0)\n\ts_barrier" ::: "memory");
        for (int s = sb; s < se; ++s) step(s, sb, se);
        if (!nostore) { unsigned char* op = ob + (size_t)(64 * (dir ? 128 - se : se - 1)) * 2048; const LAS unsigned char* ot = lds + S_O + ((se - 1) & 1) * S_OT + (tid >> 4) * OROW + (tid & 15) * 16;
#pragma unroll
          for (int p = 0; p < 2; ++p) *(GAS v4u*)(op + (size_t)(32 * p) * 2048) = *(const LAS v4u*)(ot + 32 * p * OROW); }
        asm volatile("s_waitcnt vmcnt(0)" ::: "memory");
        if (seg == 0) mid();
    }
}
}
__global__ void __launch_bounds__(NWAVES * 64, 2) mega(Args args) {
    extern __shared__ __attribute__((aligned(16))) unsigned char lds[];
    Frame F;
    F.lds = (LAS unsigned char*)lds; F.MISC = (volatile LAS unsigned*)(F.lds + MISC_OFF);
    F.tid = threadIdx.x; F.lane = F.tid & 63; F.wave = __builtin_amdgcn_readfirstlane(F.tid >> 6);
    F.G = gridDim.x; { const int bx = blockIdx.x; F.vcu = (F.G % 8 == 0) ? (bx % 8) * (F.G / 8) + bx / 8 : bx; }
    unsigned char* ws = args.ws;
    F.ctl = (gu32*)(ws + WS_CTL);
    for (int u = F.tid; u < (LDS_BYTES - LDSCTL_OFF) / 4; u += NWAVES * 64) ((LAS unsigned*)(F.lds + LDSCTL_OFF))[u] = 0u;
    __syncthreads();
    XcdBarrier bar = xcd_barrier_post((unsigned*)(F.ctl + CW_BAR) + args.li * XCD_BAR_WORDS, F.MISC + 8);
    const int lo = args.ph_lo, hi = args.ph_hi;
#define IN(k) (lo <= (k) && (k) < hi)
#define BOTH(k) (IN(k) && IN((k) + 1))
    ProjOut P{(bf16*)(ws + WS_AQ), (bf16*)(ws + WS_AK), (bf16*)(ws + WS_AV), (bf16*)(ws + WS_SAG), (bf16*)(ws + WS_GQ), (bf16*)(ws + WS_GK), (bf16*)(ws + WS_GV), (bf16*)(ws + WS_SGG), (float*)(ws + WS_LR)};
    if (IN(0)) { p0_mod(F, args); if (BOTH(0)) xcd_barrier(bar); }
    if (IN(1)) { p1_h(F, args); p1_weights(F, args); if (BOTH(1)) xcd_barrier(bar); }
    if (IN(2)) {
        pg8::Gemm g{(const bf16*)(ws + WS_H), (const bf16*)(ws + WS_WINT), T, 7168, DM}; pg8::StaticOrder S; S.init(T, 7168, F.G, (int)blockIdx.x);
#ifdef PROBE_G2
        S.reps = 2;
#endif
        pg8::EpiProj E{P};
        pg8::gemm_phase<pg8::EpiProj, pg8::StaticOrder, true, true>(F.lds + RING_OFF, g, S, E);
        lr_tail(F, args);
        if (BOTH(2)) xcd_barrier(bar);
    }
    if (IN(3)) {
#ifdef PROBE_P
        { int q = F.vcu; asm volatile("" : "+s"(q)); gla::prep_phase(F, args, 0, q, F.G, PROBE_P); }
#endif
        gla::prep_phase(F, args, 0, F.vcu, F.G); if (BOTH(3)) xcd_barrier(bar); }
    if (IN(4)) {
        const int ac = (F.vcu >> 2) * 3 + (F.vcu & 3) - 1, anc = (F.G >> 2) * 3;
#ifdef PROBE_S
        if ((F.vcu & 3) == 0) { int q = F.vcu >> 2; asm volatile("" : "+s"(q)); gla::scan_unit(F, args, q, [&]() {}, PROBE_S); }
#endif
        if ((F.vcu & 3) == 0) gla::scan_unit(F, args, F.vcu >> 2, [&]() { xcd_barrier(bar); });
        else { gla::prep_phase(F, args, 1, ac, anc); xcd_barrier(bar);
#ifdef PROBE_A2
            { int q = ac; asm volatile("" : "+s"(q)); att::attn_phase(F, args, q, anc, PROBE_A2); }
#endif
            att::attn_phase(F, args, ac, anc);
        }
        if (BOTH(4)) xcd_barrier(bar); }
    if (IN(5)) { p5_combine(F, args); if (BOTH(5)) xcd_barrier(bar); }
    if (IN(6)) {
        pg8::Gemm g{(const bf16*)(ws + WS_H), (const bf16*)(ws + WS_WOUTT), T, DM, DM}; pg8::StaticOrder S; S.init(T, DM, F.G, (int)blockIdx.x);
#ifdef PROBE_G6
        S.reps = 2;
#endif
        pg8::EpiY E{(bf16*)(ws + WS_Y)};
        pg8::gemm_phase<pg8::EpiY, pg8::StaticOrder, true, true>(F.lds + RING_OFF, g, S, E);
        if (BOTH(6)) xcd_barrier(bar);
    }
    if (IN(7)) { p7_final(F, args); }
#undef IN
#undef BOTH
}
extern "C" void kernel_launch(void* const* d_in, const int* in_sizes, int n_in, void* d_out, int out_size, void* d_ws, size_t ws_size, hipStream_t stream) {
    static int grid = 0;
    if (grid == 0) {
        if (n_in != 13 || ws_size < WS_END || out_size != T * DM) { fprintf(stderr, "kernel_launch: unexpected problem (n_in %d, ws %zu, out %d)\n", n_in, ws_size, out_size); grid = -1; return; }
        int dev = 0, cus = 0, per_cu = 0;
        if (hipGetDevice(&dev) != hipSuccess || hipDeviceGetAttribute(&cus, hipDeviceAttributeMultiprocessorCount, dev) != hipSuccess) { grid = -1; return; }
        if (hipFuncSetAttribute((const void*)mega, hipFuncAttributeMaxDynamicSharedMemorySize, LDS_BYTES) != hipSuccess) { fprintf(stderr, "kernel_launch: hipFuncSetAttribute failed\n"); grid = -1; return; }
        if (hipOccupancyMaxActiveBlocksPerMultiprocessor(&per_cu, (const void*)mega, NWAVES * 64, LDS_BYTES) != hipSuccess || per_cu < 1) { fprintf(stderr, "kernel_launch: occupancy query says %d\n", per_cu); }
        (void)hipGetLastError();
        grid = cus;
    }
    if (grid < 0) return;
    (void)hipMemsetAsync((char*)d_ws + WS_CTL, 0, CTL_ZERO_BYTES, stream);
    Args a{};
    for (int i = 0; i < 13; ++i) a.in[i] = (const float*)d_in[i];
    a.out = (float*)d_out; a.ws = (unsigned char*)d_ws;
    unsigned char* ws = (unsigned char*)d_ws;
#ifndef PROBE_DUP
#define PROBE_DUP -1
#endif
#ifndef PROBE_REPS
#define PROBE_REPS 2
#endif
#ifndef PROBE_SUB
#define PROBE_SUB 2
#endif
    a.ph_lo = 0; a.ph_hi = 8; a.li = 0; a.dup_phase = PROBE_DUP; a.dup_reps = PROBE_REPS; a.dup_sub = PROBE_SUB;
    hipLaunchKernelGGL(mega, dim3(grid), dim3(NWAVES * 64), LDS_BYTES, stream, a);
}
```

Baseline: 1.636 ms.

## Overlap GLA prep with scan via per-chunk publish counters and defer W_out transpose

Replaces the global barriers around the GLA prep and scan phases with fine-grained per-chunk publish counters, so scan CUs can start once their needed prep units are ready (just-in-time prep). Prep loads are software-pipelined into registers, and the out-projection weight transpose moves off the critical path to run after attention. The mod-vector phase now signals through a counter instead of a full barrier. Also included: SiLU moves from the projection epilogue into the combine phase, wider vectorised loads in the weight transpose, a GEMM group-M of 4 for the output projection, and several compile-time probing knobs. The added spin-wait synchronisation brings ordering and fence risks and more control complexity.

```diff
diff --git a/kernel.hip b/kernel.hip
--- a/kernel.hip
+++ b/kernel.hip
@@ -10,7 +10,7 @@
 constexpr float LOG2E = 1.4426950408889634f;
 constexpr float C2 = 0.125f * LOG2E;
 constexpr size_t MiB = 1u << 20;
-constexpr size_t WS_CTL = 0, CTL_ZERO_BYTES = 1 * MiB, WS_MOD = 1 * MiB, WS_SSP = 1 * MiB + 512 * 1024  , WS_WINT = 2 * MiB, WS_WOUTT = 32 * MiB,
+constexpr size_t WS_CTL = 0, CTL_ZERO_BYTES = 384 * 1024  , WS_MOD = 1 * MiB, WS_SSP = 1 * MiB + 512 * 1024  , WS_WINT = 2 * MiB, WS_WOUTT = 32 * MiB,
                  WS_H = 40 * MiB  ,
                  WS_AQ = 168 * MiB, WS_AK = 232 * MiB, WS_AV = 296 * MiB, WS_SAG = 360 * MiB, WS_GQ = 424 * MiB, WS_GK = 456 * MiB, WS_GV = 488 * MiB,
                  WS_SGG = 552 * MiB, WS_LR = 616 * MiB, WS_OP = 620 * MiB  , WS_LSE = 812 * MiB  , WS_OF = 818 * MiB, WS_OB = 882 * MiB,
@@ -47,12 +47,12 @@
 struct Gemm { const bf16_t* A; const bf16_t* Bt; int M, N, K; };
 
 struct StaticOrder {
-    int nM, nN, nwg, G, c, reps;
-    __host__ __device__ void init(int M, int N, int G_, int c_) { nM = M / BM; nN = N / BM; nwg = nM * nN; G = G_; c = c_; reps = 1; }
+    int nM, nN, nwg, G, c, reps, wgm;
+    __host__ __device__ void init(int M, int N, int G_, int c_) { nM = M / BM; nN = N / BM; nwg = nM * nN; G = G_; c = c_; reps = 1; wgm = WGM; }
     __host__ __device__ bool next(int i, Unit& u) const {
         const long L = (long)i * G + c; if (L >= (long)nwg * reps) return false;
         int wgid = (int)(L % nwg); { const int q = nwg / NXCD, r = nwg % NXCD, xcd = wgid % NXCD, off = wgid / NXCD; wgid = (xcd < r ? xcd * (q + 1) : r * (q + 1) + (xcd - r) * q) + off; }
-        const int nig = WGM * nN, gid = wgid / nig, fm = gid * WGM, gsz = (nM - fm) < WGM ? (nM - fm) : WGM;
+        const int nig = wgm * nN, gid = wgid / nig, fm = gid * wgm, gsz = (nM - fm) < wgm ? (nM - fm) : wgm;
         u.pm = fm + ((wgid % nig) % gsz); u.pn = (wgid % nig) / gsz; return true;
     }
     __device__ __forceinline__ void a_ready(const Unit&) const {}
@@ -60,6 +60,9 @@
 };
 
 __device__ __forceinline__ unsigned cvt_pk_bf16(float lo, float hi) { unsigned r; asm volatile("v_cvt_pk_bf16_f32 %0, %1, %2" : "=v"(r) : "v"(lo), "v"(hi)); return r; }
+#ifndef EPI_SILU
+#define EPI_SILU 0
+#endif
 struct EpiProj {
     static constexpr bool PERM = true, AFTER_DRAIN = false;
     ProjOut P;
@@ -79,11 +82,11 @@
         if (pn < 4) { base = P.aq; ld = 1024; ct = pn; sc = C2; }
         else if (pn < 8) { base = P.ak; ld = 1024; ct = pn - 4; }
         else if (pn < 12) { base = P.av; ld = 1024; ct = pn - 8; }
-        else if (pn < 16) { base = P.sag; ld = 1024; ct = pn - 12; act = 1; }
+        else if (pn < 16) { base = P.sag; ld = 1024; ct = pn - 12; act = EPI_SILU; }
         else if (pn < 18) { base = P.gq; ld = 512; ct = pn - 16; }
         else if (pn < 20) { base = P.gk; ld = 512; ct = pn - 18; }
         else if (pn < 24) { base = P.gv; ld = 1024; ct = pn - 20; }
-        else { base = P.sgg; ld = 1024; ct = pn - 24; act = 1; }
+        else { base = P.sgg; ld = 1024; ct = pn - 24; act = EPI_SILU; }
         const int col0 = ct * BM + wc * 32 + 8 * fq;
 #pragma unroll
         for (int ai = 0; ai < 2; ++ai)
@@ -113,7 +116,7 @@
                     *(u32x4*)(rowp + bj * HALF) = w; } }
     }
 };
-template <class Epi, class Sched, bool ALIGN_EPI = false, bool SP2 = false>
+template <class Epi, class Sched, bool ALIGN_EPI = false, bool SP2 = false, int AUX_A = 0, int AUX_B = 0>
 __device__ __forceinline__ void gemm_phase(PG8_LAS unsigned char* lds, const Gemm g, const Sched& S, const Epi& E) {
     const int tid = threadIdx.x, wid = __builtin_amdgcn_readfirstlane(tid >> 6), lane = tid & 63, wr = wid >> 2, wc = wid & 3, fr = lane & 15, fq = lane >> 4;
     const int K = g.K, nt = K / BK;
@@ -129,7 +132,8 @@
 #define PG8_SA(b, h) (((b) * 2 + (h)) * HTB)
 #define PG8_SB(b, h) ((4 + (b) * 2 + (h)) * HTB)
 #define PG8_STAGE(bufoff, gbase, voff) do { _Pragma("unroll") for (int _i = 0; _i < 2; ++_i) \
-        __builtin_amdgcn_global_load_lds((const unsigned*)((const char*)(gbase) + (voff)[_i]), (PG8_LAS unsigned*)(lds + (bufoff) + ldsw + _i * 8192), 16, 0, 0); } while (0)
+        { if ((const void*)(voff) == (const void*)voffA) __builtin_amdgcn_global_load_lds((const unsigned*)((const char*)(gbase) + (voff)[_i]), (PG8_LAS unsigned*)(lds + (bufoff) + ldsw + _i * 8192), 16, 0, AUX_A); \
+          else __builtin_amdgcn_global_load_lds((const unsigned*)((const char*)(gbase) + (voff)[_i]), (PG8_LAS unsigned*)(lds + (bufoff) + ldsw + _i * 8192), 16, 0, AUX_B); } } while (0)
 #define PG8_LDA(dst, b, h) do { _Pragma("unroll") for (int m = 0; m < 4; ++m) _Pragma("unroll") for (int k = 0; k < 2; ++k) dst[m][k] = *(const PG8_LAS bf16x8*)(lds + PG8_SA(b, h) + aoff + m * 2048 + k * 1024); } while (0)
 #define PG8_LDB(dst, b, h) do { _Pragma("unroll") for (int n = 0; n < 2; ++n) _Pragma("unroll") for (int k = 0; k < 2; ++k) dst[n][k] = *(const PG8_LAS bf16x8*)(lds + PG8_SB(b, h) + boff + n * 2048 + k * 1024); } while (0)
 #define PG8_MMA(ai, bj, At, Bt) do { __builtin_amdgcn_s_setprio(1); _Pragma("unroll") for (int m = 0; m < 4; ++m) _Pragma("unroll") for (int n = 0; n < 2; ++n) _Pragma("unroll") for (int k = 0; k < 2; ++k) \
@@ -236,7 +240,7 @@
 constexpr int RING_OFF = 0, RING_BYTES = 153600;
 constexpr int LDSCTL_OFF = RING_BYTES, MISC_OFF = LDSCTL_OFF + 320;
 constexpr int LDS_BYTES = 154624;
-constexpr int CW_TMO = 0, CW_CODE = 1, CW_BAR = 4096;
+constexpr int CW_TMO = 0, CW_CODE = 1, CW_P4PUB = 2048, CW_MODRDY = 3072, CW_BAR = 4096, CW_P4CEN = 16384, CW_P4ARR = 16384 + 1024, CW_P3ARR = 16384 + 2048, CW_P3CNT = 16384 + 3072, CW_PUB = 65536  ;
 #define GAS __attribute__((address_space(1)))
 #define LAS __attribute__((address_space(3)))
 typedef unsigned v4u __attribute__((ext_vector_type(4)));
@@ -337,8 +341,10 @@
 }
 __device__ __forceinline__ void p0_transpose_item(const float* W, int K, int N, bf16* WT, LAS float* scr, int item, int lane) {
     const int nblk = N / 32, kb = item / nblk, nb = item % nblk, k0 = 64 * kb, n0 = 32 * nb;
-#pragma unroll 8
-    for (int i = 0; i < 32; ++i) { const int kk = 2 * i + (lane >> 5); scr[kk * 33 + (lane & 31)] = __builtin_nontemporal_load(W + (size_t)(k0 + kk) * N + n0 + (lane & 31)); }
+#pragma unroll
+    for (int i = 0; i < 8; ++i) { const int kk = 8 * i + (lane >> 3), cg = lane & 7;
+        const f32x4 v = __builtin_nontemporal_load((const GAS f32x4*)(W + (size_t)(k0 + kk) * N + n0 + 4 * cg));
+        LAS float* d = scr + kk * 33 + 4 * cg; d[0] = v.x; d[1] = v.y; d[2] = v.z; d[3] = v.w; }
     LDS_WAIT(); asm volatile("" ::: "memory");
     const int c = lane & 7;
 #pragma unroll
@@ -375,7 +381,7 @@
         if (F.tid < 128) { const int b = F.tid >> 5, col = F.tid & 31; float s = b_cond[32 * F.vcu + col];
 #pragma unroll
             for (int w = 0; w < 8; ++w) s += red[(w * 4 + b) * 32 + col];
-            mod[b * 3 * DM + 32 * F.vcu + col] = s; }
+            __hip_atomic_store((unsigned*)(mod + b * 3 * DM + 32 * F.vcu + col), __builtin_bit_cast(unsigned, s), __ATOMIC_RELAXED, __HIP_MEMORY_SCOPE_AGENT); }
         __syncthreads();
     }
 }
@@ -384,10 +390,15 @@
     const int gw = F.vcu * NWAVES + F.wave, NGW = F.G * NWAVES;
     bf16* wint = (bf16*)(a.ws + WS_WINT); bf16* woutt = (bf16*)(a.ws + WS_WOUTT);
     constexpr int I_IN = (DM / 64) * (NPROJ / 32), I_OUT = (DM / 64) * (DM / 32);
-    for (int it = gw; it < I_IN + I_OUT; it += NGW) {
-        if (it < I_IN) p0_transpose_item(a.in[4], DM, NPROJ, wint, scr, it, F.lane);
-        else p0_transpose_item(a.in[11], DM, DM, woutt, scr, it - I_IN, F.lane);
-    }
+    for (int it = gw; it < I_IN; it += NGW) p0_transpose_item(a.in[4], DM, NPROJ, wint, scr, it, F.lane);
+    (void)woutt; (void)I_OUT;
+}
+__device__ __forceinline__ void p1_wout(Frame& F, const Args& a, int c, int ncu) {
+    LAS float* scr = (LAS float*)(F.lds + RING_OFF + F.wave * 16384);
+    const int gw = c * NWAVES + F.wave, NGW = ncu * NWAVES;
+    bf16* woutt = (bf16*)(a.ws + WS_WOUTT);
+    constexpr int I_OUT = (DM / 64) * (DM / 32);
+    for (int it = gw; it < I_OUT; it += NGW) p0_transpose_item(a.in[11], DM, DM, woutt, scr, it, F.lane);
 }
 __device__ __forceinline__ void p1_h(Frame& F, const Args& a) {
     const float* x = a.in[0]; const float* mod = (const float*)(a.ws + WS_MOD); bf16* h = (bf16*)(a.ws + WS_H);
@@ -455,6 +466,10 @@
         for (int hf = 0; hf < 2; ++hf) { float p0[8], p1[8], p2[8], g[8], o[8];
             unpack8(__builtin_nontemporal_load((const GAS v4u*)(op + e + 8 * hf)), p0); unpack8(__builtin_nontemporal_load((const GAS v4u*)(op + (size_t)T * 1024 + e + 8 * hf)), p1); unpack8(__builtin_nontemporal_load((const GAS v4u*)(op + (size_t)2 * T * 1024 + e + 8 * hf)), p2);
             unpack8(__builtin_nontemporal_load((const GAS v4u*)(sag + e + 8 * hf)), g);
+#if !EPI_SILU
+#pragma unroll
+            for (int i = 0; i < 8; ++i) g[i] = g[i] * __builtin_amdgcn_rcpf(1.f + __builtin_amdgcn_exp2f(-LOG2E * g[i]));
+#endif
 #pragma unroll
             for (int i = 0; i < 8; ++i) o[i] = (w0 * p0[i] + w1 * p1[i] + w2 * p2[i]) * g[i];
             *(GAS v4u*)(cat + (size_t)t * 2048 + 16 * lane + 8 * hf) = pack8(o); }
@@ -467,6 +482,10 @@
         const float r = rsqrtf(ss * (1.f / 256.f) + EPS);
 #pragma unroll
         for (int hf = 0; hf < 2; ++hf) { float g[8], o[8]; unpack8(__builtin_nontemporal_load((const GAS v4u*)(sgg + e + 8 * hf)), g);
+#if !EPI_SILU
+#pragma unroll
+            for (int i = 0; i < 8; ++i) g[i] = g[i] * __builtin_amdgcn_rcpf(1.f + __builtin_amdgcn_exp2f(-LOG2E * g[i]));
+#endif
 #pragma unroll
             for (int i = 0; i < 8; ++i) o[i] = xv[8 * hf + i] * r * gn[8 * hf + i] * g[i];
             *(GAS v4u*)(cat + (size_t)t * 2048 + 1024 + 16 * lane + 8 * hf) = pack8(o); }
@@ -647,6 +666,20 @@
 #undef ATT_BAR
 }
 namespace gla {
+#ifndef JIT_PREP
+#define JIT_PREP 1
+#endif
+#ifndef JIT_LEAD
+#define JIT_LEAD 8
+#endif
+#ifndef KSEG_
+#if JIT_PREP
+#define KSEG_ 128
+#else
+#define KSEG_ 32
+#endif
+#endif
+constexpr int KSEG = KSEG_;
 constexpr int PACK_QK = 32768, PACK_ATT = 9216;
 constexpr float DKS = 0.08838834764831845f;
 __device__ __forceinline__ unsigned cvtpk(float lo, float hi) { typedef float f2 __attribute__((ext_vector_type(2))); typedef __bf16 b2 __attribute__((ext_vector_type(2))); f2 v = {lo, hi}; b2 b = __builtin_convertvector(v, b2); return __builtin_bit_cast(unsigned, b); }
@@ -660,7 +693,17 @@
 constexpr int L_QT = 0, L_KT = 64 * ROWB, L_LR = 2 * 64 * ROWB, L_G = L_LR + 64 * LRROW * 4, L_GT = L_G + 2 * 64 * GROW * 4, L_TOT = L_GT + 4096, L_KBM = L_TOT + 1024  , L_PREP_END = L_KBM + 32768;
 static_assert(L_PREP_END <= RING_BYTES, "prep LDS map");
 
-__device__ __forceinline__ void prep_unit(Frame& F, const Args& a, int uid, const int knobs = 0) {
+struct PrepIn { v4u q[2], k[2], l; };
+__device__ __forceinline__ void prep_load(const Args& a, int uid, int tid, PrepIn& in) {
+    const int b = uid >> 9, h = (uid >> 7) & 3, n = uid & 127; const size_t t0 = (size_t)b * SEQ + 64 * n;
+    const bf16* gq = (const bf16*)(a.ws + WS_GQ); const bf16* gk = (const bf16*)(a.ws + WS_GK); const float* lr = (const float*)(a.ws + WS_LR);
+#pragma unroll
+    for (int i = 0; i < 2; ++i) { const int pid = tid + 512 * i, row = pid >> 4, c16 = pid & 15; const size_t off = (t0 + row) * 512 + h * 128 + c16 * 8;
+        in.q[i] = __builtin_nontemporal_load((const GAS v4u*)(gq + off)); in.k[i] = __builtin_nontemporal_load((const GAS v4u*)(gk + off)); }
+    { const int row = tid >> 3, c16 = tid & 7; in.l = __builtin_nontemporal_load((const GAS v4u*)(lr + (t0 + row) * 32 + c16 * 4)); }
+}
+struct NoHook { __device__ __forceinline__ void operator()() const {} };
+template <class Hook = NoHook> __device__ __forceinline__ void prep_unit(Frame& F, const Args& a, int uid, PrepIn& in, int next_uid, const int knobs = 0, const Hook& hook = Hook()) {
     const int b = uid >> 9, h = (uid >> 7) & 3, n = uid & 127; const size_t t0 = (size_t)b * SEQ + 64 * n;
     const bf16* gq = (const bf16*)(a.ws + WS_GQ); const bf16* gk = (const bf16*)(a.ws + WS_GK); const float* lr = (const float*)(a.ws + WS_LR);
     LAS unsigned char* lds = F.lds; const int tid = F.tid, lane = F.lane, wid = F.wave;
@@ -670,10 +713,11 @@
 #pragma unroll
         for (int ks = 0; ks < 4; ++ks) upb[dir][ks] = up[(4 * ks + (lane >> 4)) * 512]; }
 #pragma unroll
-    for (int i = 0; i < 2; ++i) { const int pid = tid + 512 * i, row = pid >> 4, c16 = pid & 15; const size_t off = (t0 + row) * 512 + h * 128 + c16 * 8;
-        *(LAS v4u*)(lds + L_QT + row * ROWB + c16 * 16) = __builtin_nontemporal_load((const GAS v4u*)(gq + off)); *(LAS v4u*)(lds + L_KT + row * ROWB + c16 * 16) = __builtin_nontemporal_load((const GAS v4u*)(gk + off)); }
-    { const int row = tid >> 3, c16 = tid & 7; *(LAS v4u*)(lds + L_LR + row * (LRROW * 4) + c16 * 16) = __builtin_nontemporal_load((const GAS v4u*)(lr + (t0 + row) * 32 + c16 * 4)); }
+    for (int i = 0; i < 2; ++i) { const int pid = tid + 512 * i, row = pid >> 4, c16 = pid & 15;
+        *(LAS v4u*)(lds + L_QT + row * ROWB + c16 * 16) = in.q[i]; *(LAS v4u*)(lds + L_KT + row * ROWB + c16 * 16) = in.k[i]; }
+    { const int row = tid >> 3, c16 = tid & 7; *(LAS v4u*)(lds + L_LR + row * (LRROW * 4) + c16 * 16) = in.l; }
     __syncthreads();
+    if (next_uid >= 0) prep_load(a, next_uid, tid, in);
     LAS float* G = (LAS float*)(lds + L_G); LAS float* TOT = (LAS float*)(lds + L_TOT); const LAS float* LR = (const LAS float*)(lds + L_LR);
     if (!(knobs & 1)) { const int li2 = lane & 15, g2 = lane >> 4, c = 16 * wid + li2;
 #pragma unroll
@@ -698,6 +742,7 @@
               off += __shfl(sc, (dir ? 0 : 48) + li2); }
           if (g2 == 0) TOT[dir * 128 + c] = off; } }
     __syncthreads();
+    hook();
     if (knobs & 2) { __syncthreads(); return; }
     const int dir = wid >> 2, it = wid & 3, li = lane & 15, g = lane >> 4;
     const int cid = ((b * 4 + h) * 2 + dir) * 128 + n;
@@ -713,7 +758,7 @@
         v4u w; w.x = cvtpk(v[0], v[1]); w.y = cvtpk(v[2], v[3]); w.z = cvtpk(v[4], v[5]); w.w = cvtpk(v[6], v[7]); return __builtin_bit_cast(bf16x8, w); };
     bf16x8 qf[4];
 #pragma unroll
-    for (int ks = 0; ks < 4; ++ks) { qf[ks] = frag(L_QT, 16 * it + li, ks, 1.f, DKS); __builtin_nontemporal_store((v4u)(__builtin_bit_cast(v4u, qf[ks])), (GAS v4u*)(qk_pack + ((it * 4 + ks) * 64 + lane) * 16)); }
+    for (int ks = 0; ks < 4; ++ks) { qf[ks] = frag(L_QT, 16 * it + li, ks, 1.f, DKS); *((GAS v4u*)(qk_pack + ((it * 4 + ks) * 64 + lane) * 16)) = __builtin_bit_cast(v4u, qf[ks]); }
 #pragma unroll
     for (int ks = 0; ks < 4; ++ks) *(LAS v4u*)(lds + L_KBM + (((dir * 4 + it) * 4 + ks) * 64 + lane) * 16) = __builtin_bit_cast(v4u, frag(L_KT, 16 * it + li, ks, -1.f, 1.f));
     __syncthreads();
@@ -726,99 +771,186 @@
         for (int rg = 0; rg < 4; ++rg) { const int j = 16 * jt + 4 * g + rg, i = 16 * it + li; const bool keep = dir ? (j >= i) : (j <= i); at[jt][rg] = keep ? at[jt][rg] : 0.f; } }
 #pragma unroll
     for (int ks2 = 0; ks2 < 2; ++ks2) { v4u w; w.x = cvtpk(at[2 * ks2][0], at[2 * ks2][1]); w.y = cvtpk(at[2 * ks2][2], at[2 * ks2][3]); w.z = cvtpk(at[2 * ks2 + 1][0], at[2 * ks2 + 1][1]); w.w = cvtpk(at[2 * ks2 + 1][2], at[2 * ks2 + 1][3]);
-        __builtin_nontemporal_store((v4u)(w), (GAS v4u*)(att_pack + ((it * 2 + ks2) * 64 + lane) * 16)); }
+        if (!(dir ? (it >= 2 && ks2 == 0) : (it < 2 && ks2 == 1))) *((GAS v4u*)(att_pack + ((it * 2 + ks2) * 64 + lane) * 16)) = w; }
 #pragma unroll
     for (int q2 = 0; q2 < 4; ++q2) { const int ct = 2 * it + (q2 >> 1), ks2 = q2 & 1, c = 16 * ct + li; const float te = TOT[dir * 128 + c]; float v[8];
 #pragma unroll
         for (int jj = 0; jj < 8; ++jj) { const int j = 32 * ks2 + idx32(g, jj); const float kx = bf2f(*(const LAS bf16*)(lds + L_KT + j * ROWB + c * 2)); v[jj] = kx * fexp(te - Gd[j * GROW + c]); }
         v4u w; w.x = cvtpk(v[0], v[1]); w.y = cvtpk(v[2], v[3]); w.z = cvtpk(v[4], v[5]); w.w = cvtpk(v[6], v[7]);
-        __builtin_nontemporal_store((v4u)(w), (GAS v4u*)(qk_pack + 16384 + ((ct * 2 + ks2) * 64 + lane) * 16)); }
+        *((GAS v4u*)(qk_pack + 16384 + ((ct * 2 + ks2) * 64 + lane) * 16)) = w; }
     if (tid < 256) { const int d2 = tid >> 7, c = tid & 127; *(float*)(a.ws + WS_ATT + (size_t)(((b * 4 + h) * 2 + d2) * 128 + n) * PACK_ATT + 8192 + c * 4) = fexp(TOT[d2 * 128 + c]); }
     __syncthreads();
 }
 __device__ __forceinline__ void prep_phase(Frame& F, const Args& a, int set, int c, int ncu, const int knobs = 0) {
-    for (int u = c; u < 1024; u += ncu) { const int nn = u & 63, n = set == 0 ? (nn < 32 ? nn : 64 + nn) : 32 + nn; prep_unit(F, a, ((u >> 6) << 7) | n, knobs); }
-}
-
+    const int per = set == 0 ? 2 * KSEG : 128 - 2 * KSEG;
+    auto uid_of = [&](int u) { const int nn = u % per, n = set == 0 ? (nn < KSEG ? nn : 128 - 2 * KSEG + nn) : KSEG + nn; return ((u / per) << 7) | n; };
+    PrepIn in;
+    if (c < 16 * per) prep_load(a, uid_of(c), F.tid, in);
+    for (int u = c; u < 16 * per; u += ncu) prep_unit(F, a, uid_of(u), in, (u + ncu < 16 * per) ? uid_of(u + ncu) : -1, knobs);
+}
+
+__device__ __forceinline__ int uid_of_q(int q) { const int sg = q >> 5, side = (q >> 4) & 1, bh = q & 15; return (bh << 7) | (side ? 127 - sg : sg); }
+template <class Pub> __device__ __forceinline__ void prep_list(Frame& F, const Args& a, int q0, int stride, int count, const Pub& pub) {
+    PrepIn in;
+    if (count > 0 && q0 < 2048) prep_load(a, uid_of_q(q0), F.tid, in);
+    for (int k = 0; k < count; ++k) { const int q = q0 + stride * k;
+        if (q < 2048) prep_unit(F, a, uid_of_q(q), in, (k + 1 < count && q + stride < 2048) ? uid_of_q(q + stride) : -1, 0, [&]() { if (k > 0) pub(k - 1); });
+        else if (k > 0) pub(k - 1); }
+    if (count > 0) pub(count - 1);
+}
+
+__device__ __forceinline__ void wait_bar(int n) {
+    switch (n) {
+        case -1: asm volatile("s_waitcnt lgkmcnt(0)\n\ts_barrier" ::: "memory"); break;
+        case 10: asm volatile("s_waitcnt vmcnt(10) lgkmcnt(0)\n\ts_barrier" ::: "memory"); break;
+        case 9: asm volatile("s_waitcnt vmcnt(9) lgkmcnt(0)\n\ts_barrier" ::: "memory"); break;
+        case 15: asm volatile("s_waitcnt vmcnt(15) lgkmcnt(0)\n\ts_barrier" ::: "memory"); break;
+        case 14: asm volatile("s_waitcnt vmcnt(14) lgkmcnt(0)\n\ts_barrier" ::: "memory"); break;
+        case 13: asm volatile("s_waitcnt vmcnt(13) lgkmcnt(0)\n\ts_barrier" ::: "memory"); break;
+        case 5: asm volatile("s_waitcnt vmcnt(5) lgkmcnt(0)\n\ts_barrier" ::: "memory"); break;
+        case 4: asm volatile("s_waitcnt vmcnt(4) lgkmcnt(0)\n\ts_barrier" ::: "memory"); break;
+        case 8: asm volatile("s_waitcnt vmcnt(8) lgkmcnt(0)\n\ts_barrier" ::: "memory"); break;
+        case 7: asm volatile("s_waitcnt vmcnt(7) lgkmcnt(0)\n\ts_barrier" ::: "memory"); break;
+        case 3: asm volatile("s_waitcnt vmcnt(3) lgkmcnt(0)\n\ts_barrier" ::: "memory"); break;
+        case 2: asm volatile("s_waitcnt vmcnt(2) lgkmcnt(0)\n\ts_barrier" ::: "memory"); break;
+        default: asm volatile("s_waitcnt vmcnt(0) lgkmcnt(0)\n\ts_barrier" ::: "memory"); break;
+    }
+}
 constexpr int S_ATT = 0, S_DEC = 8192, S_QK = 9216, S_V = 9216 + 32768, S_BUF = S_V + 16384;
 constexpr int S_O = 2 * S_BUF, OROW = 272, S_OT = 64 * OROW;
 static_assert(S_O + 2 * S_OT <= RING_BYTES && (S_BUF % 1024) == 0, "scan LDS map");
-template <class MidFn> __device__ __forceinline__ void scan_unit(Frame& F, const Args& a, int su, const MidFn& mid, const int knobs = 0) {
-    const bool nodma = knobs & 1, nomath = knobs & 2, nostore = knobs & 4;
+struct NoPoll { __device__ __forceinline__ void operator()(int) const {} };
+template <class MidFn, class PollFn = NoPoll> __device__ __forceinline__ void scan_unit(Frame& F, const Args& a, int su, const MidFn& mid, const int knobs = 0, const PollFn& poll = PollFn()) {
+    (void)knobs;
     const int bh = su >> 2, dir = (su >> 1) & 1, half = su & 1, b = bh >> 2, h = bh & 3;
     const int cid0 = ((b * 4 + h) * 2 + dir) * 128;
-    LAS unsigned char* lds = F.lds; const int tid = F.tid, lane = F.lane, wid = F.wave, li = lane & 15, g = lane >> 4;
+    LAS unsigned char* lds = F.lds; const int lane = F.lane, wid = F.wave, li = lane & 15, g = lane >> 4;
+    const bool comp = wid < 4; const int cw = wid & 3;
     const unsigned char* gvb = a.ws + WS_GV + (size_t)b * SEQ * 2048 + h * 512 + half * 256;
-    unsigned char* ob = a.ws + (dir ? WS_OB : WS_OF) + (size_t)b * SEQ * 2048 + h * 512 + half * 256 + (size_t)(tid >> 4) * 2048 + (tid & 15) * 16;
-    const int ow = (16 * wid + 4 * g) * 2 + li * OROW;
+    const int ctid = cw * 64 + lane;
+    unsigned char* ob = a.ws + (dir ? WS_OB : WS_OF) + (size_t)b * SEQ * 2048 + h * 512 + half * 256 + (size_t)(ctid >> 4) * 2048 + (ctid & 15) * 16;
+    const int ow = (32 * cw + 4 * g) * 2 + li * OROW;
     const unsigned lds0 = (unsigned)(size_t)lds;
-    int pk[8]; unsigned pvo[8], plo[8];
-#pragma unroll
-    for (int j = 0; j < 8; ++j) { const int p = wid + 8 * j;
-        if (p < 9) { pk[j] = 0; pvo[j] = p * 1024 + lane * 16; plo[j] = S_ATT + p * 1024; }
-        else if (p < 41) { pk[j] = 1; pvo[j] = (p - 9) * 1024 + lane * 16; plo[j] = S_QK + (p - 9) * 1024; }
-        else if (p < 57) { const int pv = p - 41, row = 4 * pv + (lane >> 4), c = (lane & 15) ^ (2 * (row & 7)); pk[j] = 2; pvo[j] = row * 2048 + c * 16; plo[j] = S_V + pv * 1024; }
-        else { pk[j] = 3; pvo[j] = 0; plo[j] = 0; } }
-    auto issue = [&](int n, int bufoff) {
+    int xk[10]; unsigned xvo[10], xlo[10]; int yk[5]; unsigned yvo[5], ylo[5];
+#pragma unroll
+    for (int j = 0; j < 10; ++j) { const int iq = cw + 4 * j;
+        if (iq < 6) { const int ix = dir ? (iq < 4 ? iq : 2 * iq - 3) : (iq < 2 ? 2 * iq : iq + 2); xk[j] = 0; xvo[j] = ix * 1024 + lane * 16; xlo[j] = S_ATT + ix * 1024; }
+        else if (iq < 22) { xk[j] = 1; xvo[j] = (iq - 6) * 1024 + lane * 16; xlo[j] = S_QK + (iq - 6) * 1024; }
+        else if (iq < 38) { const int pv = iq - 22, row = 4 * pv + (lane >> 4), c = (lane & 15) ^ (2 * (row & 7)); xk[j] = 2; xvo[j] = row * 2048 + c * 16; xlo[j] = S_V + pv * 1024; }
+        else { xk[j] = 3; xvo[j] = 0; xlo[j] = 0; } }
+    const int nx = (cw < 2) ? 10 : 9;
+#pragma unroll
+    for (int j = 0; j < 5; ++j) { const int iy = cw + 4 * j;
+        if (iy == 0) { yk[j] = 0; yvo[j] = 8 * 1024 + lane * 16; ylo[j] = S_ATT + 8 * 1024; }
+        else if (iy < 17) { yk[j] = 1; yvo[j] = (16 + iy - 1) * 1024 + lane * 16; ylo[j] = S_QK + (16 + iy - 1) * 1024; }
+        else { yk[j] = 3; yvo[j] = 0; ylo[j] = 0; } }
+    const int ny = (cw == 0) ? 5 : 4;
+    auto issue_x = [&](int n, int bufoff) {
         const int cid = cid0 + n; const unsigned char* b0 = a.ws + WS_ATT + (size_t)cid * PACK_ATT; const unsigned char* b1 = a.ws + WS_H + (size_t)cid * PACK_QK; const unsigned char* b2 = gvb + (size_t)(64 * n) * 2048;
 #pragma unroll
-        for (int j = 0; j < 8; ++j) { if (pk[j] == 2) glds16s<true>(b2, pvo[j], lds0 + bufoff + plo[j]);
-            else if (pk[j] != 3) glds16s<false>(pk[j] == 0 ? b0 : b1, pvo[j], lds0 + bufoff + plo[j]); }
+        for (int j = 0; j < 10; ++j) { if (xk[j] == 2) glds16s<true>(b2, xvo[j], lds0 + bufoff + xlo[j]);
+            else if (xk[j] != 3) glds16s<false>(xk[j] == 0 ? b0 : b1, xvo[j], lds0 + bufoff + xlo[j]); }
     };
-    f32x4 S[8];
-#pragma unroll
-    for (int ct = 0; ct < 8; ++ct) S[ct] = (f32x4){0.f, 0.f, 0.f, 0.f};
+    auto issue_y = [&](int n, int bufoff) {
+        const int cid = cid0 + n; const unsigned char* b0 = a.ws + WS_ATT + (size_t)cid * PACK_ATT; const unsigned char* b1 = a.ws + WS_H + (size_t)cid * PACK_QK;
+#pragma unroll
+        for (int j = 0; j < 5; ++j) if (yk[j] != 3) glds16s<false>(yk[j] == 0 ? b0 : b1, yvo[j], lds0 + bufoff + ylo[j]);
+    };
+    f32x4 S[8][2];
+#pragma unroll
+    for (int ct = 0; ct < 8; ++ct) { S[ct][0] = (f32x4){0.f, 0.f, 0.f, 0.f}; S[ct][1] = S[ct][0]; }
     const int vq = li >> 2, vp = li & 3;
-    const int voff = (4 * g + vq) * 256 + (((2 * wid + (vp >> 1)) ^ (2 * ((4 * (g & 1) + vq)))) * 16) + 8 * (vp & 1);
+    int voff[2];
+#pragma unroll
+    for (int vt = 0; vt < 2; ++vt) voff[vt] = (4 * g + vq) * 256 + (((2 * (2 * cw + vt) + (vp >> 1)) ^ (2 * ((4 * (g & 1) + vq)))) * 16) + 8 * (vp & 1);
+    { const int z0 = dir ? 4 : 1, z1 = dir ? 6 : 3;
+      if (F.tid < 256) { const int q = F.tid >> 6, l = F.tid & 63; *(LAS v4u*)(lds + (q >> 1) * S_BUF + S_ATT + ((q & 1) ? z1 : z0) * 1024 + l * 16) = (v4u){0u, 0u, 0u, 0u}; } }
     __builtin_amdgcn_s_waitcnt(0);
-    auto step = [&](int s, int sb, int se) __attribute__((always_inline)) {
+#define SCAN_BAR() asm volatile("s_waitcnt lgkmcnt(0)\n\ts_barrier" ::: "memory")
+    auto store_tile = [&](int buf, int n) __attribute__((always_inline)) {
+        unsigned char* op = ob + (size_t)(64 * n) * 2048; const LAS unsigned char* ot = lds + S_O + buf * S_OT + (ctid >> 4) * OROW + (ctid & 15) * 16;
+#pragma unroll
+        for (int p = 0; p < 4; ++p) *(GAS v4u*)(op + (size_t)(16 * p) * 2048) = *(const LAS v4u*)(ot + 16 * p * OROW); };
+    auto cstep = [&](int s, int sb) __attribute__((always_inline)) {
         const int n = dir ? 127 - s : s; const int bufoff = (s & 1) * S_BUF;
-        if (!nostore && s > sb) { unsigned char* op = ob + (size_t)(64 * (dir ? n + 1 : n - 1)) * 2048; const LAS unsigned char* ot = lds + S_O + ((s - 1) & 1) * S_OT + (tid >> 4) * OROW + (tid & 15) * 16;
-#pragma unroll
-          for (int p = 0; p < 2; ++p) *(GAS v4u*)(op + (size_t)(32 * p) * 2048) = *(const LAS v4u*)(ot + 32 * p * OROW); }
-        if (s + 1 < se && !nodma) issue(dir ? 126 - s : s + 1, S_BUF - bufoff);
+#if JIT_PREP
+        { const int d_ = s + 2 - JIT_LEAD; if (cw == 0 && d_ >= 0 && d_ < 64 - JIT_LEAD && d_ % 6 == 0) poll(d_ / 6); }
+#endif
+        if (s > sb) store_tile((s - 1) & 1, dir ? n + 1 : n - 1);
         const LAS unsigned char* B = lds + bufoff;
-        if (!nomath) {
-        bf16x8 vf[2];
-#pragma unroll
-        for (int ks2 = 0; ks2 < 2; ++ks2) { const s16x4 lo = vtr(B + S_V + voff + ks2 * 8192), hh = vtr(B + S_V + voff + ks2 * 8192 + 4096); vf[ks2] = (bf16x8){lo[0], lo[1], lo[2], lo[3], hh[0], hh[1], hh[2], hh[3]}; }
-        bf16x8 sf[4];
-#pragma unroll
-        for (int ks = 0; ks < 4; ++ks) { v4u w; w.x = cvtpk(S[2 * ks][0], S[2 * ks][1]); w.y = cvtpk(S[2 * ks][2], S[2 * ks][3]); w.z = cvtpk(S[2 * ks + 1][0], S[2 * ks + 1][1]); w.w = cvtpk(S[2 * ks + 1][2], S[2 * ks + 1][3]); sf[ks] = __builtin_bit_cast(bf16x8, w); }
+        bf16x8 vf[2][2];
+#pragma unroll
+        for (int vt = 0; vt < 2; ++vt)
+#pragma unroll
+            for (int ks2 = 0; ks2 < 2; ++ks2) { const s16x4 lo = vtr(B + S_V + voff[vt] + ks2 * 8192), hh = vtr(B + S_V + voff[vt] + ks2 * 8192 + 4096); vf[vt][ks2] = (bf16x8){lo[0], lo[1], lo[2], lo[3], hh[0], hh[1], hh[2], hh[3]}; }
+        bf16x8 sf[2][4];
+#pragma unroll
+        for (int vt = 0; vt < 2; ++vt)
+#pragma unroll
+            for (int ks = 0; ks < 4; ++ks) { v4u w; w.x = cvtpk(S[2 * ks][vt][0], S[2 * ks][vt][1]); w.y = cvtpk(S[2 * ks][vt][2], S[2 * ks][vt][3]); w.z = cvtpk(S[2 * ks + 1][vt][0], S[2 * ks + 1][vt][1]); w.w = cvtpk(S[2 * ks + 1][vt][2], S[2 * ks + 1][vt][3]); sf[vt][ks] = __builtin_bit_cast(bf16x8, w); }
 #define SB() __builtin_amdgcn_sched_barrier(0)
 #define LOADO(D, mt) do { _Pragma("unroll") for (int k_ = 0; k_ < 4; ++k_) D[k_] = *(const LAS bf16x8*)(B + S_QK + (((mt) * 4 + k_) * 64 + lane) * 16); \
                           _Pragma("unroll") for (int k_ = 0; k_ < 2; ++k_) D[4 + k_] = *(const LAS bf16x8*)(B + S_ATT + (((mt) * 2 + k_) * 64 + lane) * 16); } while (0)
-#define MMAO(D, mt) do { f32x4 o_ = (f32x4){0.f, 0.f, 0.f, 0.f}; _Pragma("unroll") for (int k_ = 0; k_ < 4; ++k_) o_ = __builtin_amdgcn_mfma_f32_16x16x32_bf16(sf[k_], D[k_], o_, 0, 0, 0); \
-                         _Pragma("unroll") for (int k_ = 0; k_ < 2; ++k_) o_ = __builtin_amdgcn_mfma_f32_16x16x32_bf16(vf[k_], D[4 + k_], o_, 0, 0, 0); *(LAS v2u*)(otile + (16 * (mt)) * OROW) = (v2u){cvtpk(o_[0], o_[1]), cvtpk(o_[2], o_[3])}; } while (0)
+#define MMAO(D, mt) do { f32x4 o0_ = (f32x4){0.f, 0.f, 0.f, 0.f}, o1_ = o0_; \
+                         _Pragma("unroll") for (int k_ = 0; k_ < 4; ++k_) { o0_ = __builtin_amdgcn_mfma_f32_16x16x32_bf16(sf[0][k_], D[k_], o0_, 0, 0, 0); o1_ = __builtin_amdgcn_mfma_f32_16x16x32_bf16(sf[1][k_], D[k_], o1_, 0, 0, 0); } \
+                         _Pragma("unroll") for (int k_ = 0; k_ < 2; ++k_) { o0_ = __builtin_amdgcn_mfma_f32_16x16x32_bf16(vf[0][k_], D[4 + k_], o0_, 0, 0, 0); o1_ = __builtin_amdgcn_mfma_f32_16x16x32_bf16(vf[1][k_], D[4 + k_], o1_, 0, 0, 0); } \
+                         *(LAS v2u*)(otile + (16 * (mt)) * OROW) = (v2u){cvtpk(o0_[0], o0_[1]), cvtpk(o0_[2], o0_[3])}; *(LAS v2u*)(otile + 32 + (16 * (mt)) * OROW) = (v2u){cvtpk(o1_[0], o1_[1]), cvtpk(o1_[2], o1_[3])}; } while (0)
 #define LOADS(D, V, c2) do { _Pragma("unroll") for (int k_ = 0; k_ < 4; ++k_) D[k_] = *(const LAS bf16x8*)(B + S_QK + 16384 + (((c2) * 4 + k_) * 64 + lane) * 16); \
                              V[0] = *(const LAS f32x4*)(B + S_DEC + (32 * (c2) + 4 * g) * 4); V[1] = *(const LAS f32x4*)(B + S_DEC + (32 * (c2) + 16 + 4 * g) * 4); } while (0)
-#define MMAS(D, V, c2) do { _Pragma("unroll") for (int t_ = 0; t_ < 2; ++t_) { S[2 * (c2) + t_] = S[2 * (c2) + t_] * V[t_]; \
-                            _Pragma("unroll") for (int k_ = 0; k_ < 2; ++k_) S[2 * (c2) + t_] = __builtin_amdgcn_mfma_f32_16x16x32_bf16(D[2 * t_ + k_], vf[k_], S[2 * (c2) + t_], 0, 0, 0); } } while (0)
+#define MMAS(D, V, c2) do { _Pragma("unroll") for (int t_ = 0; t_ < 2; ++t_) { S[2 * (c2) + t_][0] = S[2 * (c2) + t_][0] * V[t_]; S[2 * (c2) + t_][1] = S[2 * (c2) + t_][1] * V[t_]; \
+                            _Pragma("unroll") for (int k_ = 0; k_ < 2; ++k_) { S[2 * (c2) + t_][0] = __builtin_amdgcn_mfma_f32_16x16x32_bf16(D[2 * t_ + k_], vf[0][k_], S[2 * (c2) + t_][0], 0, 0, 0); \
+                                                                               S[2 * (c2) + t_][1] = __builtin_amdgcn_mfma_f32_16x16x32_bf16(D[2 * t_ + k_], vf[1][k_], S[2 * (c2) + t_][1], 0, 0, 0); } } } while (0)
         LAS unsigned char* otile = lds + S_O + (s & 1) * S_OT + ow;
         bf16x8 fa[6], fb[6]; f32x4 da[2], db[2];
         LOADO(fa, 0); SB(); LOADO(fb, 1); SB(); MMAO(fa, 0); SB(); LOADO(fa, 2); SB(); MMAO(fb, 1); SB(); LOADO(fb, 3); SB(); MMAO(fa, 2); SB();
-        LOADS(fa, da, 0); SB(); MMAO(fb, 3); SB(); LOADS(fb, db, 1); SB(); MMAS(fa, da, 0); SB(); LOADS(fa, da, 2); SB(); MMAS(fb, db, 1); SB(); LOADS(fb, db, 3); SB(); MMAS(fa, da, 2); SB(); MMAS(fb, db, 3); SB();
+        MMAO(fb, 3); SB();
+        SCAN_BAR();
+        SB(); LOADS(fa, da, 0); SB(); LOADS(fb, db, 1); SB(); MMAS(fa, da, 0); SB(); LOADS(fa, da, 2); SB(); MMAS(fb, db, 1); SB(); LOADS(fb, db, 3); SB(); MMAS(fa, da, 2); SB(); MMAS(fb, db, 3); SB();
 #undef LOADO
 #undef MMAO
 #undef LOADS
 #undef MMAS
 #undef SB
+        SCAN_BAR();
+    };
+    auto lstep = [&](int s, int sb, int se) __attribute__((always_inline)) {
+        const int bufoff = (s & 1) * S_BUF;
+        if (s + 1 < se) issue_y(dir ? 126 - s : s + 1, S_BUF - bufoff);
+        wait_bar(s + 1 < se ? nx + ny : 0);
+        if (s + 2 < se) issue_x(dir ? 125 - s : s + 2, bufoff);
+        wait_bar((s + 1 < se ? ny : 0) + (s + 2 < se ? nx : 0));
+    };
+    for (int seg = 0; seg < 2; ++seg) { const int sb = seg ? KSEG : 0, se = seg ? 128 : KSEG;
+        if (sb < se) {
+        asm volatile("s_waitcnt vmcnt(0) lgkmcnt(0)\n\ts_barrier" ::: "memory");
+        if (!comp) { issue_x(dir ? 127 - sb : sb, (sb & 1) * S_BUF); issue_y(dir ? 127 - sb : sb, (sb & 1) * S_BUF);
+            if (sb + 1 < se) issue_x(dir ? 126 - sb : sb + 1, S_BUF - (sb & 1) * S_BUF); }
+        asm volatile("s_waitcnt vmcnt(0) lgkmcnt(0)\n\ts_barrier" ::: "memory");
+        if (comp) { for (int s = sb; s < se; ++s) cstep(s, sb);
+            store_tile((se - 1) & 1, dir ? 128 - se : se - 1); }
+        else for (int s = sb; s < se; ++s) lstep(s, sb, se);
+        asm volatile("s_waitcnt vmcnt(0)" ::: "memory");
         }
-        asm volatile("s_waitcnt vmcnt(0) lgkmcnt(0)\n\ts_barrier" ::: "memory");
-    };
-    for (int seg = 0; seg < 2; ++seg) { const int sb = seg ? 32 : 0, se = seg ? 128 : 32;
-        asm volatile("s_waitcnt vmcnt(0) lgkmcnt(0)\n\ts_barrier" ::: "memory");
-        issue(dir ? 127 - sb : sb, (sb & 1) * S_BUF);
-        asm volatile("s_waitcnt vmcnt(0) lgkmcnt(0)\n\ts_barrier" ::: "memory");
-        for (int s = sb; s < se; ++s) step(s, sb, se);
-        if (!nostore) { unsigned char* op = ob + (size_t)(64 * (dir ? 128 - se : se - 1)) * 2048; const LAS unsigned char* ot = lds + S_O + ((se - 1) & 1) * S_OT + (tid >> 4) * OROW + (tid & 15) * 16;
-#pragma unroll
-          for (int p = 0; p < 2; ++p) *(GAS v4u*)(op + (size_t)(32 * p) * 2048) = *(const LAS v4u*)(ot + 32 * p * OROW); }
-        asm volatile("s_waitcnt vmcnt(0)" ::: "memory");
         if (seg == 0) mid();
     }
-}
-}
+#undef SCAN_BAR
+}
+}
+#ifndef P2_ALIGN
+#define P2_ALIGN true
+#endif
+#ifndef P6_ALIGN
+#define P6_ALIGN true
+#endif
+#ifndef P6_AUXA
+#define P6_AUXA 0
+#endif
+#ifndef P2_AUXA
+#define P2_AUXA 0
+#endif
+#ifndef P2_AUXB
+#define P2_AUXB 0
+#endif
 __global__ void __launch_bounds__(NWAVES * 64, 2) mega(Args args) {
     extern __shared__ __attribute__((aligned(16))) unsigned char lds[];
     Frame F;
@@ -830,48 +962,103 @@
     for (int u = F.tid; u < (LDS_BYTES - LDSCTL_OFF) / 4; u += NWAVES * 64) ((LAS unsigned*)(F.lds + LDSCTL_OFF))[u] = 0u;
     __syncthreads();
     XcdBarrier bar = xcd_barrier_post((unsigned*)(F.ctl + CW_BAR) + args.li * XCD_BAR_WORDS, F.MISC + 8);
+    if (F.tid == 0 && (F.vcu & 3) != 0) (void)xb_add((unsigned*)(F.ctl + CW_P4CEN) + bar.x * 64, 1u);
     const int lo = args.ph_lo, hi = args.ph_hi;
 #define IN(k) (lo <= (k) && (k) < hi)
 #define BOTH(k) (IN(k) && IN((k) + 1))
     ProjOut P{(bf16*)(ws + WS_AQ), (bf16*)(ws + WS_AK), (bf16*)(ws + WS_AV), (bf16*)(ws + WS_SAG), (bf16*)(ws + WS_GQ), (bf16*)(ws + WS_GK), (bf16*)(ws + WS_GV), (bf16*)(ws + WS_SGG), (float*)(ws + WS_LR)};
-    if (IN(0)) { p0_mod(F, args); if (BOTH(0)) xcd_barrier(bar); }
-    if (IN(1)) { p1_h(F, args); p1_weights(F, args); if (BOTH(1)) xcd_barrier(bar); }
+    if (IN(0)) { p0_mod(F, args);
+        if (F.vcu < 192) { asm volatile("s_waitcnt vmcnt(0)" ::: "memory"); __syncthreads(); if (F.tid == 0) (void)xb_add((unsigned*)(F.ctl + CW_MODRDY) + args.li * 64, 1u); } }
+    if (IN(1)) { p1_weights(F, args);
+        if (F.tid == 0) { unsigned* cnt = (unsigned*)(F.ctl + CW_MODRDY) + args.li * 64; XB_SPIN(xb_ld(cnt) < 192u, bar.bar); __builtin_amdgcn_fence(__ATOMIC_ACQUIRE, "agent"); asm volatile("s_waitcnt vmcnt(0)" ::: "memory"); }
+        __syncthreads();
+        p1_h(F, args); if (BOTH(1)) xcd_barrier(bar); }
     if (IN(2)) {
         pg8::Gemm g{(const bf16*)(ws + WS_H), (const bf16*)(ws + WS_WINT), T, 7168, DM}; pg8::StaticOrder S; S.init(T, 7168, F.G, (int)blockIdx.x);
+#ifdef P2_WGM
+        S.wgm = P2_WGM;
+#endif
 #ifdef PROBE_G2
         S.reps = 2;
 #endif
         pg8::EpiProj E{P};
-        pg8::gemm_phase<pg8::EpiProj, pg8::StaticOrder, true, true>(F.lds + RING_OFF, g, S, E);
+        pg8::gemm_phase<pg8::EpiProj, pg8::StaticOrder, P2_ALIGN, true, P2_AUXA, P2_AUXB>(F.lds + RING_OFF, g, S, E);
         lr_tail(F, args);
         if (BOTH(2)) xcd_barrier(bar);
     }
+#if JIT_PREP
+    if (IN(3)) {
+        gla::prep_list(F, args, F.vcu, 256, JIT_LEAD / 8, [&](int) {});
+        asm volatile("s_waitcnt vmcnt(0)" ::: "memory"); __syncthreads();
+        unsigned* c3 = (unsigned*)(F.ctl + CW_P3CNT) + args.li * 64;
+        if (F.tid == 0) { __builtin_amdgcn_s_waitcnt(0);
+            const unsigned nmine = xb_ld(&bar.bar[XB_XCNT(bar.x)]);
+            const unsigned old = xb_add((unsigned*)(F.ctl + CW_P3ARR) + bar.x * 64, 1u);
+            if (old + 1u == nmine) { __builtin_amdgcn_fence(__ATOMIC_RELEASE, "agent"); asm volatile("s_waitcnt vmcnt(0)" ::: "memory"); (void)xb_add(c3, nmine); }
+            if ((F.vcu & 3) == 0) { XB_SPIN(xb_ld(c3) < (unsigned)F.G, bar.bar); __builtin_amdgcn_fence(__ATOMIC_ACQUIRE, "agent"); asm volatile("s_waitcnt vmcnt(0)" ::: "memory"); } }
+        __syncthreads(); }
+    if (IN(4)) {
+        const int ac = (F.vcu >> 2) * 3 + (F.vcu & 3) - 1, anc = (F.G >> 2) * 3;
+        if ((F.vcu & 3) == 0) gla::scan_unit(F, args, F.vcu >> 2, [&]() {}, 0, [&](int j) {
+            if (F.lane == 0) { unsigned* pj = (unsigned*)(F.ctl + CW_PUB) + j * 2048 + 1024; XB_SPIN(xb_ld(pj) < (unsigned)anc, bar.bar); }
+            __builtin_amdgcn_fence(__ATOMIC_ACQUIRE, "agent"); asm volatile("s_waitcnt vmcnt(0)" ::: "memory"); });
+        else {
+            gla::prep_list(F, args, 32 * JIT_LEAD + ac, anc, (2048 - 32 * JIT_LEAD + 191) / 192, [&](int k) {
+                asm volatile("s_waitcnt vmcnt(0)" ::: "memory"); __syncthreads();
+                if (F.tid == 0) { __builtin_amdgcn_s_waitcnt(0);
+                    const unsigned nmine = xb_ld((unsigned*)(F.ctl + CW_P4CEN) + bar.x * 64);
+                    const unsigned old = xb_add((unsigned*)(F.ctl + CW_PUB) + k * 2048 + bar.x * 64, 1u);
+                    if (old + 1u == nmine) { __builtin_amdgcn_fence(__ATOMIC_RELEASE, "agent"); asm volatile("s_waitcnt vmcnt(0)" ::: "memory"); (void)xb_add((unsigned*)(F.ctl + CW_PUB) + k * 2048 + 1024, nmine); } } });
+            att::attn_phase(F, args, ac, anc);
+            p1_wout(F, args, ac, anc);
+        }
+#else
     if (IN(3)) {
 #ifdef PROBE_P
         { int q = F.vcu; asm volatile("" : "+s"(q)); gla::prep_phase(F, args, 0, q, F.G, PROBE_P); }
 #endif
-        gla::prep_phase(F, args, 0, F.vcu, F.G); if (BOTH(3)) xcd_barrier(bar); }
+        gla::prep_phase(F, args, 0, F.vcu, F.G);
+        if (BOTH(3)) {
+            asm volatile("s_waitcnt vmcnt(0)" ::: "memory"); __syncthreads();
+            unsigned* c3 = (unsigned*)(F.ctl + CW_P3CNT) + args.li * 64;
+            if (F.tid == 0) { __builtin_amdgcn_s_waitcnt(0);
+                const unsigned nmine = xb_ld(&bar.bar[XB_XCNT(bar.x)]);
+                const unsigned old = xb_add((unsigned*)(F.ctl + CW_P3ARR) + bar.x * 64, 1u);
+                if (old + 1u == nmine) { __builtin_amdgcn_fence(__ATOMIC_RELEASE, "agent"); asm volatile("s_waitcnt vmcnt(0)" ::: "memory"); (void)xb_add(c3, nmine); }
+                if ((F.vcu & 3) == 0) { XB_SPIN(xb_ld(c3) < (unsigned)F.G, bar.bar); __builtin_amdgcn_fence(__ATOMIC_ACQUIRE, "agent"); asm volatile("s_waitcnt vmcnt(0)" ::: "memory"); } }
+            __syncthreads(); } }
     if (IN(4)) {
         const int ac = (F.vcu >> 2) * 3 + (F.vcu & 3) - 1, anc = (F.G >> 2) * 3;
 #ifdef PROBE_S
         if ((F.vcu & 3) == 0) { int q = F.vcu >> 2; asm volatile("" : "+s"(q)); gla::scan_unit(F, args, q, [&]() {}, PROBE_S); }
 #endif
-        if ((F.vcu & 3) == 0) gla::scan_unit(F, args, F.vcu >> 2, [&]() { xcd_barrier(bar); });
-        else { gla::prep_phase(F, args, 1, ac, anc); xcd_barrier(bar);
+        unsigned* p4cnt = (unsigned*)(F.ctl + CW_P4PUB) + args.li * 64;
+        if ((F.vcu & 3) == 0) gla::scan_unit(F, args, F.vcu >> 2, [&]() {
+            if (F.tid == 0) { XB_SPIN(xb_ld(p4cnt) < (unsigned)anc, bar.bar); __builtin_amdgcn_fence(__ATOMIC_ACQUIRE, "agent"); asm volatile("s_waitcnt vmcnt(0)" ::: "memory"); }
+            __syncthreads(); });
+        else { gla::prep_phase(F, args, 1, ac, anc);
+            asm volatile("s_waitcnt vmcnt(0)" ::: "memory"); __syncthreads();
+            if (F.tid == 0) { __builtin_amdgcn_s_waitcnt(0);
+                const unsigned nmine = xb_ld((unsigned*)(F.ctl + CW_P4CEN) + bar.x * 64);
+                const unsigned old = xb_add((unsigned*)(F.ctl + CW_P4ARR) + bar.x * 64, 1u);
+                if (old + 1u == nmine) { __builtin_amdgcn_fence(__ATOMIC_RELEASE, "agent"); asm volatile("s_waitcnt vmcnt(0)" ::: "memory"); (void)xb_add(p4cnt, nmine); } }
 #ifdef PROBE_A2
             { int q = ac; asm volatile("" : "+s"(q)); att::attn_phase(F, args, q, anc, PROBE_A2); }
 #endif
             att::attn_phase(F, args, ac, anc);
+            p1_wout(F, args, ac, anc);
         }
+#endif
         if (BOTH(4)) xcd_barrier(bar); }
     if (IN(5)) { p5_combine(F, args); if (BOTH(5)) xcd_barrier(bar); }
     if (IN(6)) {
         pg8::Gemm g{(const bf16*)(ws + WS_H), (const bf16*)(ws + WS_WOUTT), T, DM, DM}; pg8::StaticOrder S; S.init(T, DM, F.G, (int)blockIdx.x);
+        S.wgm = 4;
 #ifdef PROBE_G6
         S.reps = 2;
 #endif
         pg8::EpiY E{(bf16*)(ws + WS_Y)};
-        pg8::gemm_phase<pg8::EpiY, pg8::StaticOrder, true, true>(F.lds + RING_OFF, g, S, E);
+        pg8::gemm_phase<pg8::EpiY, pg8::StaticOrder, P6_ALIGN, true, P6_AUXA, 0>(F.lds + RING_OFF, g, S, E);
         if (BOTH(6)) xcd_barrier(bar);
     }
     if (IN(7)) { p7_final(F, args); }
```

After: 1.554 ms. 5.0% less time.
